# Kernel tuning notes

Hardware: AMD Instinct MI355X
Metric: run time of the kernel (lower is better)

## Reference

```python
"""One inference step (1 trunk layer) of a hybrid causal decoder with Hymba-style parallel head groups.

Layer: x -> x + W_out[ concat( dilated sliding-window attention (3 dilation groups, denominator-weighted),
                               short gated conv mixer ) ]( RMSNorm(x) )
        -> + squared-ReLU MLP( RMSNorm(.) ) ; final RMSNorm.  No positional encoding (NoPE).

Inputs:
  x_prompt        (BATCH, SEQ, D_MODEL)          positions 0..SEQ-1
  x_sample        (DEC_BATCH, DEC_SEQ, D_MODEL)  positions PAST_LEN..PAST_LEN+DEC_SEQ-1
  cache_kv_w128   (DEPTH, DEC_BATCH, min(128, PAST_LEN), 2, HEADS_PER_GROUP, HEAD_DIM)   last rows of K/V (group w=128,d=1)
  cache_kv_w512   (DEPTH, DEC_BATCH, min(512, PAST_LEN), 2, HEADS_PER_GROUP, HEAD_DIM)   (group w=512,d=4)
  cache_kv_w2048  (DEPTH, DEC_BATCH, min(2048, PAST_LEN), 2, HEADS_PER_GROUP, HEAD_DIM)  (group w=2048,d=16)
  state_conv      (DEPTH, DEC_BATCH, CONV_K-1, CONV_CH)  last (width-1) conv input rows (C * h)
  weights: norm_attn_g (DEPTH,D), w_in (DEPTH,D,IN_WIDTH), conv_w (DEPTH,CONV_K,CONV_CH), w_out (DEPTH,MIX_WIDTH,D),
           norm_mlp_g (DEPTH,D), w_up (DEPTH,D,D_FF), w_down (DEPTH,D_FF,D), norm_final_g (D,)

Output tuple:
  (y_prompt        (BATCH, SEQ, D_MODEL),
   y_sample        (DEC_BATCH, DEC_SEQ, D_MODEL),
   new_kv_w128_p   (DEPTH, BATCH, min(128, SEQ), 2, H, HD),
   new_kv_w512_p   (DEPTH, BATCH, min(512, SEQ), 2, H, HD),
   new_kv_w2048_p  (DEPTH, BATCH, min(2048, SEQ), 2, H, HD),
   new_conv_p      (DEPTH, BATCH, CONV_K-1, CONV_CH),
   new_kv_w128_s   (DEPTH, DEC_BATCH, min(128, PAST_LEN+DEC_SEQ), 2, H, HD),
   new_kv_w512_s   (DEPTH, DEC_BATCH, min(512, PAST_LEN+DEC_SEQ), 2, H, HD),
   new_kv_w2048_s  (DEPTH, DEC_BATCH, min(2048, PAST_LEN+DEC_SEQ), 2, H, HD),
   new_conv_s      (DEPTH, DEC_BATCH, CONV_K-1, CONV_CH))
"""
import jax, jax.numpy as jnp
from jax import lax

D_MODEL = 1024
BATCH = 8
SEQ = 8192
DEPTH = 1
DEC_BATCH = 128
DEC_SEQ = 8
PAST_LEN = 8192

WINDOWS = (128, 512, 2048)
DILATIONS = (1, 4, 16)
N_GROUPS = 3
HEADS_PER_GROUP = 4
HEAD_DIM = D_MODEL // 16
GROUP_WIDTH = HEADS_PER_GROUP * HEAD_DIM
ATTN_WIDTH = N_GROUPS * GROUP_WIDTH
CONV_CH = D_MODEL - ATTN_WIDTH
MIX_WIDTH = ATTN_WIDTH + CONV_CH
CONV_K = 3
IN_WIDTH = 3 * ATTN_WIDTH + 3 * CONV_CH
SPLITS = (ATTN_WIDTH, 2 * ATTN_WIDTH, 3 * ATTN_WIDTH,
          3 * ATTN_WIDTH + CONV_CH, 3 * ATTN_WIDTH + 2 * CONV_CH)
D_FF = 4 * D_MODEL
QBLOCK = 128
EPS = 1e-6


def rmsnorm(x, g):
    xf = x.astype(jnp.float32)
    y = xf * lax.rsqrt(jnp.mean(xf * xf, axis=-1, keepdims=True) + EPS)
    return (y * g.astype(jnp.float32)).astype(x.dtype)


def dilated_group_attn(q, k_ctx, v_ctx, q_idx, dilation, n_keys):
    """q: [B,T,H,HD]; k_ctx,v_ctx: [B,N,H,HD]; q_idx: [T] context index of each query.
    Each query reads context rows at distances 0, d, 2d, ..., n_keys-1 times d (gathered by stride).
    Returns output [B,T,H,HD] and log softmax denominator [B,T,H]."""
    idx = q_idx[:, None] - dilation * jnp.arange(n_keys, dtype=jnp.int32)[None, :]
    valid = idx >= 0
    idx = jnp.maximum(idx, 0)
    k_g = jnp.take(k_ctx, idx, axis=1)
    v_g = jnp.take(v_ctx, idx, axis=1)
    s = jnp.einsum("bthd,btkhd->bhtk", q, k_g).astype(jnp.float32) * (HEAD_DIM ** -0.5)
    s = jnp.where(valid[None, None], s, -jnp.inf)
    lse = jax.nn.logsumexp(s, axis=-1)
    p = jnp.exp(s - lse[..., None])
    o = jnp.einsum("bhtk,btkhd->bthd", p.astype(v_ctx.dtype), v_g)
    return o, jnp.transpose(lse, (0, 2, 1))


def attend_groups(q, k_ctxs, v_ctxs, q_idxs):
    """q: [B,T,G,H,HD]. Runs the three (window, dilation) groups and weights each head slot's
    group outputs by their softmax denominators (softmax over groups of log-denominators)."""
    b, t = q.shape[0], q.shape[1]
    outs, lses = [], []
    for g in range(N_GROUPS):
        o, lse = dilated_group_attn(q[:, :, g], k_ctxs[g], v_ctxs[g], q_idxs[g],
                                    DILATIONS[g], WINDOWS[g] // DILATIONS[g] + 1)
        outs.append(o)
        lses.append(lse)
    o = jnp.stack(outs, axis=2)
    lse = jnp.stack(lses, axis=2)
    alpha = jax.nn.softmax(lse, axis=2)
    return (o * alpha[..., None].astype(o.dtype)).reshape(b, t, ATTN_WIDTH)


def mixing_sublayer(xn, kv_pasts, conv_past, w_in, conv_w, w_out, blocked):
    """Parallel head groups: one combined input projection, attention groups + gated conv, one output projection."""
    b, t, _ = xn.shape
    proj = jnp.einsum("btd,de->bte", xn, w_in)
    q, k, v, gate_b, gate_c, h = jnp.split(proj, SPLITS, axis=-1)
    q = q.reshape(b, t, N_GROUPS, HEADS_PER_GROUP, HEAD_DIM)
    k = k.reshape(b, t, N_GROUPS, HEADS_PER_GROUP, HEAD_DIM)
    v = v.reshape(b, t, N_GROUPS, HEADS_PER_GROUP, HEAD_DIM)

    k_ctxs, v_ctxs, q_idxs, new_kv = [], [], [], []
    for g in range(N_GROUPS):
        kv_new = jnp.stack([k[:, :, g], v[:, :, g]], axis=2)
        if kv_pasts is None:
            ctx = kv_new
            base = 0
        else:
            ctx = jnp.concatenate([kv_pasts[g], kv_new], axis=1)
            base = kv_pasts[g].shape[1]
        n_ctx = ctx.shape[1]
        k_ctxs.append(ctx[:, :, 0])
        v_ctxs.append(ctx[:, :, 1])
        q_idxs.append(base + jnp.arange(t, dtype=jnp.int32))
        new_kv.append(ctx[:, n_ctx - min(WINDOWS[g], n_ctx):])

    if blocked:
        def block_fn(start):
            qb = lax.dynamic_slice_in_dim(q, start, QBLOCK, axis=1)
            idx = start + jnp.arange(QBLOCK, dtype=jnp.int32)
            return attend_groups(qb, k_ctxs, v_ctxs, [idx] * N_GROUPS)
        starts = jnp.arange(t // QBLOCK, dtype=jnp.int32) * QBLOCK
        attn = lax.map(block_fn, starts)
        attn = jnp.transpose(attn, (1, 0, 2, 3)).reshape(b, t, ATTN_WIDTH)
    else:
        attn = attend_groups(q, k_ctxs, v_ctxs, q_idxs)

    u = gate_c * h
    past = jnp.zeros((b, CONV_K - 1, CONV_CH), u.dtype) if conv_past is None else conv_past
    cctx = jnp.concatenate([past, u], axis=1)
    y = conv_w[0] * cctx[:, 0:t]
    for j in range(1, CONV_K):
        y = y + conv_w[j] * cctx[:, j:j + t]
    conv_out = gate_b * y
    new_conv = cctx[:, cctx.shape[1] - (CONV_K - 1):]

    mixed = jnp.concatenate([attn, conv_out], axis=-1)
    return jnp.einsum("bte,ed->btd", mixed, w_out), new_kv, new_conv


def squared_relu_mlp(x, w_up, w_down):
    hdn = jnp.square(jax.nn.relu(jnp.einsum("btd,df->btf", x, w_up)))
    return jnp.einsum("btf,fd->btd", hdn, w_down)


def run_trunk(x, kv_caches, conv_state, norm_attn_g, w_in, conv_w, w_out,
              norm_mlp_g, w_up, w_down, norm_final_g, blocked):
    new_kv = [[], [], []]
    new_conv = []
    for l in range(DEPTH):
        kv_pasts = None if kv_caches is None else [c[l] for c in kv_caches]
        cpast = None if conv_state is None else conv_state[l]
        mix, kv_l, conv_l = mixing_sublayer(rmsnorm(x, norm_attn_g[l]), kv_pasts, cpast,
                                            w_in[l], conv_w[l], w_out[l], blocked)
        x = x + mix
        x = x + squared_relu_mlp(rmsnorm(x, norm_mlp_g[l]), w_up[l], w_down[l])
        for g in range(N_GROUPS):
            new_kv[g].append(kv_l[g])
        new_conv.append(conv_l)
    y = rmsnorm(x, norm_final_g)
    return (y, jnp.stack(new_kv[0]), jnp.stack(new_kv[1]), jnp.stack(new_kv[2]), jnp.stack(new_conv))


def setup_inputs(seed: int = 0) -> dict:
    key = jax.random.key(seed)
    ks = jax.random.split(key, 16)
    f32 = jnp.float32
    lens = [min(w, PAST_LEN) for w in WINDOWS]
    return {
        "x_prompt": jax.random.normal(ks[0], (BATCH, SEQ, D_MODEL), f32),
        "x_sample": jax.random.normal(ks[1], (DEC_BATCH, DEC_SEQ, D_MODEL), f32),
        "cache_kv_w128": jax.random.normal(ks[2], (DEPTH, DEC_BATCH, lens[0], 2, HEADS_PER_GROUP, HEAD_DIM), f32),
        "cache_kv_w512": jax.random.normal(ks[3], (DEPTH, DEC_BATCH, lens[1], 2, HEADS_PER_GROUP, HEAD_DIM), f32),
        "cache_kv_w2048": jax.random.normal(ks[4], (DEPTH, DEC_BATCH, lens[2], 2, HEADS_PER_GROUP, HEAD_DIM), f32),
        "state_conv": 0.5 * jax.random.normal(ks[5], (DEPTH, DEC_BATCH, CONV_K - 1, CONV_CH), f32),
        "norm_attn_g": 1.0 + 0.02 * jax.random.normal(ks[6], (DEPTH, D_MODEL), f32),
        "w_in": jax.random.normal(ks[7], (DEPTH, D_MODEL, IN_WIDTH), f32) * D_MODEL ** -0.5,
        "conv_w": jax.random.normal(ks[8], (DEPTH, CONV_K, CONV_CH), f32) * CONV_K ** -0.5,
        "w_out": jax.random.normal(ks[9], (DEPTH, MIX_WIDTH, D_MODEL), f32) * MIX_WIDTH ** -0.5,
        "norm_mlp_g": 1.0 + 0.02 * jax.random.normal(ks[10], (DEPTH, D_MODEL), f32),
        "w_up": jax.random.normal(ks[11], (DEPTH, D_MODEL, D_FF), f32) * D_MODEL ** -0.5,
        "w_down": jax.random.normal(ks[12], (DEPTH, D_FF, D_MODEL), f32) * D_FF ** -0.5,
        "norm_final_g": 1.0 + 0.02 * jax.random.normal(ks[13], (D_MODEL,), f32),
    }


def reference(x_prompt, x_sample, cache_kv_w128, cache_kv_w512, cache_kv_w2048, state_conv,
              norm_attn_g, w_in, conv_w, w_out, norm_mlp_g, w_up, w_down, norm_final_g):
    y_prompt, kv128_p, kv512_p, kv2048_p, conv_p = run_trunk(
        x_prompt, None, None, norm_attn_g, w_in, conv_w, w_out,
        norm_mlp_g, w_up, w_down, norm_final_g, True)
    y_sample, kv128_s, kv512_s, kv2048_s, conv_s = run_trunk(
        x_sample, [cache_kv_w128, cache_kv_w512, cache_kv_w2048], state_conv,
        norm_attn_g, w_in, conv_w, w_out, norm_mlp_g, w_up, w_down, norm_final_g, False)
    return (y_prompt, y_sample, kv128_p, kv512_p, kv2048_p, conv_p,
            kv128_s, kv512_s, kv2048_s, conv_s)
```

## Files before the change

kernel.hip:

```cpp
#include <hip/hip_runtime.h>
#include <cstdio>
#include <cstdint>
#include <hip/hip_cooperative_groups.h>
namespace cg = cooperative_groups;
namespace pg8 {
#define PG8_LAS __attribute__((address_space(3)))
typedef unsigned short bf16_t;
typedef short bf16x8 __attribute__((ext_vector_type(8)));
typedef float f32x4 __attribute__((ext_vector_type(4)));
typedef unsigned u32x4 __attribute__((ext_vector_type(4)));
constexpr int BM = 256, BK = 64, HALF = 128, HTB = HALF * BK * 2  , STAGE_BYTES = 8 * HTB, NXCD = 8, WGM = 8;

__host__ __device__ __forceinline__ int lds_byte(int r, int c) { const int st = (r >> 4) * 2 + (c >> 5), rr = r & 15, cc = c & 31, ob = rr * 64 + cc * 2; return st * 1024 + (ob ^ (((ob >> 9) & 1) << 5)); }
__host__ __device__ __forceinline__ void stage_rc(int b, int& R, int& C) { const int st = b / 1024, sb = b % 1024, swz = sb ^ (((sb >> 9) & 1) << 5); R = (st >> 1) * 16 + swz / 64; C = (st & 1) * 32 + (swz % 64) / 2; }
__host__ __device__ __forceinline__ int perm32(int rho) { const int n = rho >> 4, i = rho & 15; return 8 * (i >> 2) + 4 * n + (i & 3); }

struct Unit { int pm, pn, lin; };
struct Gemm { const bf16_t* A; const bf16_t* Bt; int M, N, K; };

struct StaticOrder {
    int nM, nN, nwg, G, c;
    __host__ __device__ void init(int M, int N, int G_, int c_) { nM = M / BM; nN = N / BM; nwg = nM * nN; G = G_; c = c_; }
    __host__ __device__ bool next(int i, Unit& u) const {
        const long L = (long)i * G + c; if (L >= nwg) return false;
        int wgid = (int)L; { const int q = nwg / NXCD, r = nwg % NXCD, xcd = wgid % NXCD, off = wgid / NXCD; wgid = (xcd < r ? xcd * (q + 1) : r * (q + 1) + (xcd - r) * q) + off; }
        const int nig = WGM * nN, gid = wgid / nig, fm = gid * WGM, gsz = (nM - fm) < WGM ? (nM - fm) : WGM;
        u.pm = fm + ((wgid % nig) % gsz); u.pn = (wgid % nig) / gsz; u.lin = (int)L; return true;
    }
    __device__ __forceinline__ void a_ready(const Unit&) const {}
    __device__ __forceinline__ void done(const Unit&) const {}
};

__device__ __forceinline__ unsigned cvt_pk_bf16(float lo, float hi) { unsigned r; asm volatile("v_cvt_pk_bf16_f32 %0, %1, %2" : "=v"(r) : "v"(lo), "v"(hi)); return r; }
typedef float f32x2 __attribute__((ext_vector_type(2)));
constexpr int NCP = 6, CP_CHUNK = 512 * NCP;
constexpr int CP_C0 = 128 * 5, CP_C1 = 128 * 21, CP_C2 = 128 * 85, CP_NCHUNK = CP_C0 + CP_C1 + CP_C2;
struct CopyJob { const float *s0, *s1, *s2; float *d0, *d1, *d2; int base; };
__device__ __forceinline__ void cp_chunk(const CopyJob& cj, int chunk, const float*& sp, float*& dp, int& so, int& dof) {
    chunk = chunk >= CP_NCHUNK ? CP_NCHUNK - 1 : chunk;
    if (chunk < CP_C0) { const int b = chunk / 5, k = (chunk - b * 5) * CP_CHUNK; sp = cj.s0; dp = cj.d0; so = ((b * 128 + 8) * 128 + k) * 16; dof = (b * 128 * 128 + k) * 16; }
    else if (chunk < CP_C0 + CP_C1) { const int i = chunk - CP_C0, b = i / 21, k = (i - b * 21) * CP_CHUNK; sp = cj.s1; dp = cj.d1; so = ((b * 512 + 8) * 128 + k) * 16; dof = (b * 512 * 128 + k) * 16; }
    else { const int i = chunk - CP_C0 - CP_C1, b = i / 85, k = (i - b * 85) * CP_CHUNK; sp = cj.s2; dp = cj.d2; so = ((b * 2048 + 8) * 128 + k) * 16; dof = (b * 2048 * 128 + k) * 16; }
}
template <int MODE> struct EpiScaleBf16 {
    static constexpr bool PERM = true, AFTER_DRAIN = false;
    bf16_t* O; int ldc; const float* rs; float eps; CopyJob cj;
    __device__ __forceinline__ void operator()(const f32x4 (&acc)[2][2][4][2], const Unit& u, int wr, int wc, int fr, int fq) const {
        const int row0 = u.pm * BM + wr * 64 + fr; const int col0 = u.pn * BM + wc * 32 + 8 * fq;
        float sc[8];
        if (MODE == 0) {
#pragma unroll
            for (int i = 0; i < 8; ++i) sc[i] = rs[row0 + (i >> 2) * HALF + (i & 3) * 16];
        } else {
            f32x4 pv[8];
#pragma unroll
            for (int i = 0; i < 8; ++i) pv[i] = *(const f32x4*)(rs + (size_t)(row0 + (i >> 2) * HALF + (i & 3) * 16) * 16 + 4 * fq);
#pragma unroll
            for (int i = 0; i < 8; ++i) { float ss = (pv[i][0] + pv[i][1]) + (pv[i][2] + pv[i][3]); ss += __shfl_xor(ss, 16); ss += __shfl_xor(ss, 32);
                sc[i] = __builtin_amdgcn_rsqf(ss * (1.0f / 1024.0f) + eps); }
        }
        u32x4 cpa[NCP], cpb[NCP]; const float *spa, *spb; float *dpa, *dpb; int soa, sob, doa, dob;
        { const int ch = __builtin_amdgcn_readfirstlane(2 * (cj.base + u.lin)); cp_chunk(cj, ch, spa, dpa, soa, doa); cp_chunk(cj, ch + 1, spb, dpb, sob, dob); }
        const int toff = threadIdx.x * 16;
        { const __amdgpu_buffer_rsrc_t ra = __builtin_amdgcn_make_buffer_rsrc((void*)spa, 0, 0x7fffffff, 0x00020000), rb = __builtin_amdgcn_make_buffer_rsrc((void*)spb, 0, 0x7fffffff, 0x00020000);
#pragma unroll
          for (int j = 0; j < NCP; ++j) cpa[j] = __builtin_amdgcn_raw_buffer_load_b128(ra, toff, soa + j * 8192, 0);
#pragma unroll
          for (int j = 0; j < NCP; ++j) cpb[j] = __builtin_amdgcn_raw_buffer_load_b128(rb, toff, sob + j * 8192, 0); }
        asm volatile("" ::: "memory");
#pragma unroll
        for (int ai = 0; ai < 2; ++ai)
#pragma unroll
            for (int m = 0; m < 4; ++m) { const int row = row0 + ai * HALF + m * 16; const float s1 = sc[ai * 4 + m];
                bf16_t* rowp = O + (size_t)row * ldc + col0;
#pragma unroll
                for (int bj = 0; bj < 2; ++bj) { f32x4 v0 = acc[ai][bj][m][0] * s1, v1 = acc[ai][bj][m][1] * s1;
                    if (MODE == 1) {
#pragma unroll
                        for (int e = 0; e < 4; ++e) { const float x0 = fmaxf(v0[e], 0.f), x1 = fmaxf(v1[e], 0.f); v0[e] = x0 * x0; v1[e] = x1 * x1; } }
                    u32x4 w; w.x = cvt_pk_bf16(v0[0], v0[1]); w.y = cvt_pk_bf16(v0[2], v0[3]); w.z = cvt_pk_bf16(v1[0], v1[1]); w.w = cvt_pk_bf16(v1[2], v1[3]);
                    *(u32x4*)(rowp + bj * HALF) = w; } }
        asm volatile("" ::: "memory");
        { const __amdgpu_buffer_rsrc_t ra = __builtin_amdgcn_make_buffer_rsrc((void*)dpa, 0, 0x7fffffff, 0x00020000), rb = __builtin_amdgcn_make_buffer_rsrc((void*)dpb, 0, 0x7fffffff, 0x00020000);
#pragma unroll
          for (int j = 0; j < NCP; ++j) __builtin_amdgcn_raw_buffer_store_b128(cpa[j], ra, toff, doa + j * 8192, 0);
#pragma unroll
          for (int j = 0; j < NCP; ++j) __builtin_amdgcn_raw_buffer_store_b128(cpb[j], rb, toff, dob + j * 8192, 0); }
    }
};
template <bool WB> struct EpiRes {
    static constexpr bool PERM = false, AFTER_DRAIN = false;
    const float* base0; const float* base1; int split_row; float* out; bf16_t* xb; float* stats;
    __device__ __forceinline__ void operator()(const f32x4 (&acc)[2][2][4][2], const Unit& u, int wr, int wc, int fr, int fq) const {
        typedef unsigned u32x2v __attribute__((ext_vector_type(2)));
        const int col0 = u.pn * BM + wc * 32 + 4 * fq; const int rt0 = u.pm * BM;
        const float* base = rt0 < split_row ? base0 : base1; const int rsub = rt0 < split_row ? 0 : split_row;
#pragma unroll
        for (int ai = 0; ai < 2; ++ai)
#pragma unroll
            for (int m = 0; m < 4; ++m) { const int r = rt0 + ai * HALF + wr * 64 + m * 16 + fr; const size_t off = (size_t)r * 1024 + col0, offb = (size_t)(r - rsub) * 1024 + col0; float ss = 0.f;
#pragma unroll
                for (int bj = 0; bj < 2; ++bj)
#pragma unroll
                    for (int n = 0; n < 2; ++n) { const f32x4 bs = *(const f32x4*)(base + offb + bj * HALF + n * 16); const f32x4 o = bs + acc[ai][bj][m][n];
                        *(f32x4*)(out + off + bj * HALF + n * 16) = o;
                        if (WB) { u32x2v w; w.x = cvt_pk_bf16(o[0], o[1]); w.y = cvt_pk_bf16(o[2], o[3]); *(u32x2v*)(xb + off + bj * HALF + n * 16) = w; }
                        ss += (o[0] * o[0] + o[1] * o[1]) + (o[2] * o[2] + o[3] * o[3]); }
                ss += __shfl_xor(ss, 16); ss += __shfl_xor(ss, 32);
                if (fq == 0) stats[(size_t)r * 16 + u.pn * 4 + wc] = ss;
                if (m & 1) asm volatile("" ::: "memory"); }
    }
};

template <class Epi, class Sched, bool ALIGN_EPI = false, bool SP2 = false>
__device__ __forceinline__ void gemm_phase(PG8_LAS unsigned char* lds, const Gemm g, const Sched& S, const Epi& E) {
    const int tid = threadIdx.x, wid = __builtin_amdgcn_readfirstlane(tid >> 6), lane = tid & 63, wr = wid >> 2, wc = wid & 3, fr = lane & 15, fq = lane >> 4;
    const int K = g.K, nt = K / BK;
    unsigned voffA[2], voffB[2];
#pragma unroll
    for (int i = 0; i < 2; ++i) { int R, C; stage_rc(tid * 16 + i * 8192, R, C); const int Rb = Epi::PERM ? ((R & ~31) + perm32(R & 31)) : R;
        voffA[i] = (unsigned)(R * K + C) * 2u; voffB[i] = (unsigned)(Rb * K + C) * 2u; }
    const size_t kstep = (size_t)(BK * 2);
    const size_t hstep = (size_t)HALF * K * 2;
    const size_t tstep = 2 * hstep;
    const unsigned ldsw = (unsigned)wid * 1024u;
    const int aoff = lds_byte(wr * 64 + fr, fq * 8), boff = lds_byte(wc * 32 + fr, fq * 8);
#define PG8_SA(b, h) (((b) * 2 + (h)) * HTB)
#define PG8_SB(b, h) ((4 + (b) * 2 + (h)) * HTB)
#define PG8_STAGE(bufoff, gbase, voff) do { _Pragma("unroll") for (int _i = 0; _i < 2; ++_i) \
        __builtin_amdgcn_global_load_lds((const unsigned*)((const char*)(gbase) + (voff)[_i]), (PG8_LAS unsigned*)(lds + (bufoff) + ldsw + _i * 8192), 16, 0, 0); } while (0)
#define PG8_LDA(dst, b, h) do { _Pragma("unroll") for (int m = 0; m < 4; ++m) _Pragma("unroll") for (int k = 0; k < 2; ++k) dst[m][k] = *(const PG8_LAS bf16x8*)(lds + PG8_SA(b, h) + aoff + m * 2048 + k * 1024); } while (0)
#define PG8_LDB(dst, b, h) do { _Pragma("unroll") for (int n = 0; n < 2; ++n) _Pragma("unroll") for (int k = 0; k < 2; ++k) dst[n][k] = *(const PG8_LAS bf16x8*)(lds + PG8_SB(b, h) + boff + n * 2048 + k * 1024); } while (0)
#define PG8_MMA(ai, bj, At, Bt) do { __builtin_amdgcn_s_setprio(1); _Pragma("unroll") for (int m = 0; m < 4; ++m) _Pragma("unroll") for (int n = 0; n < 2; ++n) _Pragma("unroll") for (int k = 0; k < 2; ++k) \
        acc[ai][bj][m][n] = __builtin_amdgcn_mfma_f32_16x16x32_bf16(Bt[n][k], At[m][k], acc[ai][bj][m][n], 0, 0, 0); __builtin_amdgcn_s_setprio(0); } while (0)
#define PG8_WAIT_V(n) asm volatile("s_waitcnt vmcnt(" #n ")" ::: "memory")
#define PG8_WAIT_L(n) asm volatile("s_waitcnt lgkmcnt(" #n ")" ::: "memory")
#define PG8_BAR __builtin_amdgcn_s_barrier()
#define PG8_SCHED __builtin_amdgcn_sched_barrier(0)
    Unit cur, nxt; int ui = 0;
    if (!S.next(0, cur)) return;
    f32x4 acc[2][2][4][2];
#pragma unroll
    for (int a = 0; a < 2; ++a)
#pragma unroll
        for (int b = 0; b < 2; ++b)
#pragma unroll
            for (int m = 0; m < 4; ++m)
#pragma unroll
                for (int n = 0; n < 2; ++n) acc[a][b][m][n] = (f32x4){0.f, 0.f, 0.f, 0.f};
    bf16x8 At[4][2], B0[2][2], B1[2][2];
    const char* cA = (const char*)g.A + (size_t)cur.pm * tstep; const char* cB = (const char*)g.Bt + (size_t)cur.pn * tstep;
    S.a_ready(cur);
    if constexpr (SP2) {
        PG8_STAGE(PG8_SB(0, 0), cB, voffB); PG8_STAGE(PG8_SB(0, 1), cB + hstep, voffB); PG8_STAGE(PG8_SA(0, 0), cA, voffA); PG8_STAGE(PG8_SA(0, 1), cA + hstep, voffA);
        if (wr == 1) PG8_BAR;
        PG8_WAIT_V(2); PG8_BAR;
        PG8_STAGE(PG8_SB(1, 0), cB + kstep, voffB); PG8_STAGE(PG8_SA(1, 0), cA + kstep, voffA); PG8_STAGE(PG8_SB(1, 1), cB + hstep + kstep, voffB);
        PG8_WAIT_V(6); PG8_BAR;
    } else {
        PG8_STAGE(PG8_SB(0, 0), cB, voffB); PG8_STAGE(PG8_SA(0, 0), cA, voffA); PG8_STAGE(PG8_SB(0, 1), cB + hstep, voffB); PG8_STAGE(PG8_SA(0, 1), cA + hstep, voffA);
        if (wr == 1) PG8_BAR;
        PG8_WAIT_V(4); PG8_BAR;
        PG8_STAGE(PG8_SB(1, 0), cB + kstep, voffB); PG8_STAGE(PG8_SA(1, 0), cA + kstep, voffA); PG8_STAGE(PG8_SB(1, 1), cB + hstep + kstep, voffB);
        PG8_WAIT_V(6); PG8_BAR;
    }
    for (;;) {
        const bool has_next = S.next(ui + 1, nxt);
        const char* nA = has_next ? (const char*)g.A + (size_t)nxt.pm * tstep : cA; const char* nB = has_next ? (const char*)g.Bt + (size_t)nxt.pn * tstep : cB;
        for (int t = 0; t < nt; t += 2) {
            const bool last = (t == nt - 2);
            const char* a1 = cA + (size_t)(t + 1) * kstep;
            const char* a2 = last ? nA : cA + (size_t)(t + 2) * kstep; const char* b2 = last ? nB : cB + (size_t)(t + 2) * kstep;
            const char* a3 = a2 + kstep; const char* b3 = b2 + kstep;
            if (last && has_next) S.a_ready(nxt);
            if constexpr (SP2) {
            PG8_LDB(B0, 0, 0); PG8_LDB(B1, 0, 1); PG8_SCHED; PG8_LDA(At, 0, 0); PG8_STAGE(PG8_SA(1, 1), a1 + hstep, voffA);
            PG8_WAIT_V(8); PG8_WAIT_L(0); PG8_BAR; PG8_MMA(0, 0, At, B0); PG8_MMA(0, 1, At, B1); PG8_BAR; PG8_SCHED;
            PG8_LDA(At, 0, 1); PG8_STAGE(PG8_SB(0, 0), b2, voffB); PG8_STAGE(PG8_SB(0, 1), b2 + hstep, voffB); PG8_STAGE(PG8_SA(0, 0), a2, voffA);
            PG8_WAIT_V(8); PG8_WAIT_L(0); PG8_BAR; PG8_MMA(1, 0, At, B0); PG8_MMA(1, 1, At, B1); PG8_BAR; PG8_SCHED;
            PG8_LDB(B0, 1, 0); PG8_LDB(B1, 1, 1); PG8_SCHED; PG8_LDA(At, 1, 0); PG8_STAGE(PG8_SA(0, 1), a2 + hstep, voffA);
            PG8_WAIT_V(8); PG8_WAIT_L(0); PG8_BAR; PG8_MMA(0, 0, At, B0); PG8_MMA(0, 1, At, B1); PG8_BAR; PG8_SCHED;
            PG8_LDA(At, 1, 1); PG8_STAGE(PG8_SB(1, 0), b3, voffB); PG8_STAGE(PG8_SB(1, 1), b3 + hstep, voffB); PG8_STAGE(PG8_SA(1, 0), a3, voffA);
            PG8_WAIT_V(8); PG8_WAIT_L(0); PG8_BAR; PG8_MMA(1, 0, At, B0); PG8_MMA(1, 1, At, B1); PG8_BAR; PG8_SCHED;
            } else {
            PG8_LDB(B0, 0, 0); PG8_SCHED; PG8_LDA(At, 0, 0); PG8_STAGE(PG8_SA(1, 1), a1 + hstep, voffA);
            PG8_WAIT_L(8); PG8_BAR; PG8_WAIT_L(0); PG8_MMA(0, 0, At, B0); PG8_BAR; PG8_SCHED;
            PG8_LDB(B1, 0, 1); PG8_STAGE(PG8_SB(0, 0), b2, voffB);
            PG8_BAR; PG8_WAIT_L(0); PG8_MMA(0, 1, At, B1); PG8_BAR;
            PG8_LDA(At, 0, 1); PG8_STAGE(PG8_SA(0, 0), a2, voffA);
            PG8_BAR; PG8_WAIT_L(0); PG8_MMA(1, 0, At, B0); PG8_BAR; PG8_SCHED;
            PG8_STAGE(PG8_SB(0, 1), b2 + hstep, voffB);
            PG8_WAIT_V(6); PG8_BAR; PG8_MMA(1, 1, At, B1); PG8_BAR;
            PG8_LDB(B0, 1, 0); PG8_SCHED; PG8_LDA(At, 1, 0); PG8_STAGE(PG8_SA(0, 1), a2 + hstep, voffA);
            PG8_WAIT_L(8); PG8_BAR; PG8_WAIT_L(0); PG8_MMA(0, 0, At, B0); PG8_BAR; PG8_SCHED;
            PG8_LDB(B1, 1, 1); PG8_STAGE(PG8_SB(1, 0), b3, voffB);
            PG8_BAR; PG8_WAIT_L(0); PG8_MMA(0, 1, At, B1); PG8_BAR;
            PG8_LDA(At, 1, 1); PG8_STAGE(PG8_SA(1, 0), a3, voffA);
            PG8_BAR; PG8_WAIT_L(0); PG8_MMA(1, 0, At, B0); PG8_BAR; PG8_SCHED;
            PG8_STAGE(PG8_SB(1, 1), b3 + hstep, voffB);
            PG8_WAIT_V(6); PG8_BAR; PG8_MMA(1, 1, At, B1); PG8_BAR;
            }
        }
        if constexpr (ALIGN_EPI) { if (wr == 0) PG8_BAR; }
        if constexpr (!Epi::AFTER_DRAIN) { E(acc, cur, wr, wc, fr, fq); S.done(cur); }
        if (!has_next) break;
#pragma unroll
        for (int a = 0; a < 2; ++a)
#pragma unroll
            for (int b = 0; b < 2; ++b)
#pragma unroll
                for (int m = 0; m < 4; ++m)
#pragma unroll
                    for (int n = 0; n < 2; ++n) acc[a][b][m][n] = (f32x4){0.f, 0.f, 0.f, 0.f};
        cur = nxt; cA = nA; cB = nB; ++ui;
        if constexpr (ALIGN_EPI) { if (wr == 1) PG8_BAR; }
    }
    PG8_WAIT_V(0);
    if constexpr (!ALIGN_EPI) { if (wr == 0) PG8_BAR; }
    PG8_BAR;
    if constexpr (Epi::AFTER_DRAIN) { E.fused(acc, cur, wr, wc, fr, fq, lds, wid, lane); S.done(cur); }
#undef PG8_SA
#undef PG8_SB
#undef PG8_STAGE
#undef PG8_LDA
#undef PG8_LDB
#undef PG8_MMA
#undef PG8_WAIT_V
#undef PG8_WAIT_L
#undef PG8_BAR
#undef PG8_SCHED
}
}
#ifndef PG8_SP2
#define PG8_SP2 true
#endif
#ifndef PG8_ALIGN
#define PG8_ALIGN true
#endif
#ifndef PROBE_REP
#define PROBE_REP -1
#endif
#ifndef MK_N_LAUNCHES
#define MK_N_LAUNCHES 1
#endif

constexpr int D = 1024, FF = 4096, NIN = 3072;
constexpr int MP = 8 * 8192, MS = 128 * 8, M = MP + MS;
constexpr int TP = 8192;
constexpr float EPS = 1e-6f;
constexpr int NWAVES = 8;
#define GAS __attribute__((address_space(1)))
#define LAS __attribute__((address_space(3)))
typedef unsigned short bf16;
typedef unsigned v4u __attribute__((ext_vector_type(4)));
typedef unsigned v2u __attribute__((ext_vector_type(2)));
typedef float f32x4 __attribute__((ext_vector_type(4)));
typedef short bf16x8 __attribute__((ext_vector_type(8)));
typedef short s16x4 __attribute__((ext_vector_type(4)));
typedef float f32x16 __attribute__((ext_vector_type(16)));

constexpr size_t MiB = 1u << 20;
constexpr size_t WS_WIN = 0, WS_WOUT = 6 * MiB, WS_WUP = 8 * MiB, WS_WDN = 16 * MiB;
constexpr size_t WS_RSTD0 = 24 * MiB;
constexpr size_t WS_ST1 = 25 * MiB, WS_ST2 = 30 * MiB;
constexpr size_t WS_LSE = 35 * MiB;
constexpr size_t WS_XB = 40 * MiB;
constexpr size_t WS_PROJ = 172 * MiB;
constexpr size_t WS_MIX = 564 * MiB;
constexpr size_t WS_HB = 696 * MiB;
constexpr size_t WS_END = 1220 * MiB;
static_assert(WS_XB + (size_t)M * D * 2 <= WS_PROJ && WS_PROJ + (size_t)M * NIN * 2 <= WS_MIX && WS_MIX + (size_t)M * D * 2 <= WS_HB && WS_HB + (size_t)M * FF * 2 <= WS_END, "d_ws map");
static_assert(WS_ST1 + (size_t)M * 64 <= WS_ST2 && WS_ST2 + (size_t)M * 64 <= WS_LSE && WS_LSE + (size_t)M * 48 <= WS_XB, "d_ws map 2");

constexpr size_t O_Y = 0;
constexpr size_t O_KVP0 = (size_t)M * D;
constexpr size_t O_KVP1 = O_KVP0 + 8ull * 128 * 512;
constexpr size_t O_KVP2 = O_KVP1 + 8ull * 512 * 512;
constexpr size_t O_CVP = O_KVP2 + 8ull * 2048 * 512;
constexpr size_t O_KVS0 = O_CVP + 8ull * 2 * 256;
constexpr size_t O_KVS1 = O_KVS0 + 128ull * 128 * 512;
constexpr size_t O_KVS2 = O_KVS1 + 128ull * 512 * 512;
constexpr size_t O_CVS = O_KVS2 + 128ull * 2048 * 512;
constexpr size_t O_END = O_CVS + 128ull * 2 * 256;

constexpr int LDS_BYTES = 147456;

__device__ __forceinline__ unsigned f2bf(float f) { unsigned u = __builtin_bit_cast(unsigned, f); return (u + 0x7fffu + ((u >> 16) & 1u)) >> 16; }
__device__ __forceinline__ unsigned pk2(float lo, float hi) { return f2bf(lo) | (f2bf(hi) << 16); }
__device__ __forceinline__ float bflo(unsigned w) { return __builtin_bit_cast(float, w << 16); }
__device__ __forceinline__ float bfhi(unsigned w) { return __builtin_bit_cast(float, w & 0xffff0000u); }
__device__ __forceinline__ float wave_sum(float v) {
#pragma unroll
    for (int o = 1; o < 64; o <<= 1) v += __shfl_xor(v, o);
    return v;
}

__device__ __forceinline__ const float* pick3(int g, const float* a, const float* b, const float* c) { return g == 0 ? a : (g == 1 ? b : c); }
struct Frame {
    LAS unsigned char* lds;
    int tid, lane, wave, vcu, G;
    const float *xp, *xs, *c0, *c1, *c2, *sconv, *g_attn, *w_in, *conv_w, *w_out, *g_mlp, *w_up, *w_down, *g_fin;
    float* out;
    bf16 *Win_t, *Wout_t, *Wup_t, *Wdn_t, *XB, *PROJ, *MIX, *HB;
    float *RSTD0, *ST1, *ST2, *LSE;
};

__device__ __forceinline__ void p0_transpose_item(const float* W, const float* gk, int K, int N, bf16* WT, LAS float* scr, int item, int lane) {
    const int nblk = N / 32, kb = item / nblk, nb = item % nblk, k0 = 64 * kb, n0 = 32 * nb;
#pragma unroll 8
    for (int i = 0; i < 32; ++i) { const int kk = 2 * i + (lane >> 5); float v = W[(size_t)(k0 + kk) * N + n0 + (lane & 31)]; if (gk) v *= gk[k0 + kk]; scr[kk * 33 + (lane & 31)] = v; }
    asm volatile("s_waitcnt lgkmcnt(0)" ::: "memory");
    const int c = lane & 7;
#pragma unroll
    for (int j = 0; j < 4; ++j) { const int n = (lane >> 3) + 8 * j; const LAS float* s = scr + (8 * c) * 33 + n;
        v4u o; o.x = pk2(s[0 * 33], s[1 * 33]); o.y = pk2(s[2 * 33], s[3 * 33]); o.z = pk2(s[4 * 33], s[5 * 33]); o.w = pk2(s[6 * 33], s[7 * 33]);
        *(v4u*)(WT + (size_t)(n0 + n) * K + k0 + 8 * c) = o; }
    asm volatile("s_waitcnt lgkmcnt(0)" ::: "memory");
}
__device__ __forceinline__ void p0_prologue(Frame& F) {
    LAS float* scr = (LAS float*)(F.lds + F.wave * 16384);
    const int gw = F.vcu * NWAVES + F.wave, NGW = F.G * NWAVES;
    constexpr int I_IN = (D / 64) * (NIN / 32), I_O = (D / 64) * (D / 32), I_UP = (D / 64) * (FF / 32), I_DN = (FF / 64) * (D / 32);
    constexpr int NITEMS = I_IN + I_O + I_UP + I_DN;
    for (int it = gw; it < NITEMS; it += NGW) {
        int r = it;
        if (r < I_IN) { p0_transpose_item(F.w_in, F.g_attn, D, NIN, F.Win_t, scr, r, F.lane); continue; } r -= I_IN;
        if (r < I_O) { p0_transpose_item(F.w_out, nullptr, D, D, F.Wout_t, scr, r, F.lane); continue; } r -= I_O;
        if (r < I_UP) { p0_transpose_item(F.w_up, F.g_mlp, D, FF, F.Wup_t, scr, r, F.lane); continue; } r -= I_UP;
        p0_transpose_item(F.w_down, nullptr, FF, D, F.Wdn_t, scr, r, F.lane);
    }
    for (int m = gw; m < M; m += NGW) {
        const float* xrow = m < MP ? F.xp + (size_t)m * D : F.xs + (size_t)(m - MP) * D;
        const f32x4* xr = (const f32x4*)xrow + F.lane;
        f32x4 v[4]; float s = 0.f;
#pragma unroll
        for (int j = 0; j < 4; ++j) { v[j] = xr[64 * j]; s += (v[j].x * v[j].x + v[j].y * v[j].y) + (v[j].z * v[j].z + v[j].w * v[j].w); }
        s = wave_sum(s);
        v2u* o8 = (v2u*)(F.XB + (size_t)m * D) + F.lane;
#pragma unroll
        for (int j = 0; j < 4; ++j) { v2u w; w.x = pk2(v[j].x, v[j].y); w.y = pk2(v[j].z, v[j].w); o8[64 * j] = w; }
        if (F.lane == 0) F.RSTD0[m] = __builtin_amdgcn_rsqf(s * (1.0f / D) + EPS);
    }
}

namespace att {
constexpr int VP = 144;
constexpr float C2 = 0.125f * 1.4426950408889634f;
__device__ __forceinline__ int crow(int r, int hi) { return (r & 3) + 8 * (r >> 2) + 4 * hi; }
__device__ __forceinline__ s16x4 vtr(const LAS unsigned char* p) { return __builtin_bit_cast(s16x4, __builtin_amdgcn_ds_read_tr16_b64_v4i16((LAS s16x4*)p)); }
__device__ __forceinline__ unsigned cvtpk(float lo, float hi) { typedef float f2 __attribute__((ext_vector_type(2))); typedef __bf16 b2 __attribute__((ext_vector_type(2))); f2 v = {lo, hi}; b2 b = __builtin_convertvector(v, b2); return __builtin_bit_cast(unsigned, b); }

__device__ __forceinline__ void prompt_unit(const bf16* __restrict__ proj, bf16* __restrict__ mixed, float* __restrict__ lse, LAS unsigned char* lds, int b, int g, int h, int r, int c) {
    const int tid = threadIdx.x, lane = tid & 63, wid = __builtin_amdgcn_readfirstlane(tid >> 6), a = lane & 31, hi = lane >> 5;
    const int s = 2 * g, i0 = c * 256;
    const size_t rowb = (size_t)b * TP;
    const int colq = g * 256 + h * 64, colk = 768 + colq, colv = 1536 + colq;
    __syncthreads();
#pragma unroll
    for (int i = 0; i < 6; ++i) {
        const int id = tid + 512 * i, kk = id >> 3, ch = id & 7; int ii = i0 - 128 + kk; ii = ii < 0 ? 0 : ii;
        const v4u v = *(const v4u*)(proj + (rowb + ((size_t)ii << s) + r) * NIN + colv + ch * 8);
        *(LAS v4u*)(lds + kk * VP + ch * 16) = v;
    }
    const int qs = i0 + 32 * wid;
    bf16x8 qf[4];
    { const bf16* qp = proj + (rowb + ((size_t)(qs + a) << s) + r) * NIN + colq + hi * 8;
#pragma unroll
      for (int d0 = 0; d0 < 4; ++d0) qf[d0] = *(const bf16x8*)(qp + d0 * 16); }
    f32x16 S[5];
#pragma unroll
    for (int kb = 0; kb < 5; ++kb) {
        int ii = qs - 128 + 32 * kb + a; ii = ii < 0 ? 0 : ii;
        const bf16* kp = proj + (rowb + ((size_t)ii << s) + r) * NIN + colk + hi * 8;
        bf16x8 kf[4];
#pragma unroll
        for (int d0 = 0; d0 < 4; ++d0) kf[d0] = *(const bf16x8*)(kp + d0 * 16);
        f32x16 acc = {};
#pragma unroll
        for (int d0 = 0; d0 < 4; ++d0) acc = __builtin_amdgcn_mfma_f32_32x32x16_bf16(kf[d0], qf[d0], acc, 0, 0, 0);
        S[kb] = acc;
    }
    float mx = -INFINITY;
#pragma unroll
    for (int kb = 0; kb < 5; ++kb)
#pragma unroll
        for (int rr = 0; rr < 16; ++rr) { const int key = crow(rr, hi), ii = qs - 128 + 32 * kb + key;
            bool valid = ii >= 0; if (kb == 0) valid = valid && (key >= a); if (kb == 4) valid = valid && (key <= a);
            const float v = valid ? S[kb][rr] * C2 : -INFINITY; S[kb][rr] = v; mx = fmaxf(mx, v); }
    mx = fmaxf(mx, __shfl_xor(mx, 32));
    float l = 0.f;
#pragma unroll
    for (int kb = 0; kb < 5; ++kb)
#pragma unroll
        for (int rr = 0; rr < 16; ++rr) { const float p = __builtin_amdgcn_exp2f(S[kb][rr] - mx); S[kb][rr] = p; l += p; }
    l += __shfl_xor(l, 32);
    __syncthreads();
    f32x16 o[2]; o[0] = f32x16{}; o[1] = f32x16{};
    const LAS unsigned char* vbase = lds + (32 * wid + 4 * hi + ((lane & 15) >> 2)) * VP + (16 * ((lane >> 4) & 1) + 4 * (lane & 3)) * 2;
#pragma unroll
    for (int kb = 0; kb < 5; ++kb)
#pragma unroll
        for (int st = 0; st < 2; ++st) {
            v4u pw; pw.x = cvtpk(S[kb][8 * st + 0], S[kb][8 * st + 1]); pw.y = cvtpk(S[kb][8 * st + 2], S[kb][8 * st + 3]); pw.z = cvtpk(S[kb][8 * st + 4], S[kb][8 * st + 5]); pw.w = cvtpk(S[kb][8 * st + 6], S[kb][8 * st + 7]);
            const bf16x8 pa = __builtin_bit_cast(bf16x8, pw);
#pragma unroll
            for (int cc = 0; cc < 2; ++cc) {
                const s16x4 lo = vtr(vbase + (32 * kb + 16 * st) * VP + cc * 64), hh = vtr(vbase + (32 * kb + 16 * st + 8) * VP + cc * 64);
                const bf16x8 vf = (bf16x8){lo[0], lo[1], lo[2], lo[3], hh[0], hh[1], hh[2], hh[3]};
                o[cc] = __builtin_amdgcn_mfma_f32_32x32x16_bf16(pa, vf, o[cc], 0, 0, 0);
            }
        }
    const float linv = 1.0f / l;
#pragma unroll
    for (int rr = 0; rr < 16; ++rr) { const int q = crow(rr, hi); const float li = __shfl(linv, q);
        bf16* op = mixed + (rowb + ((size_t)(qs + q) << s) + r) * D + colq + a;
        op[0] = (bf16)f2bf(o[0][rr] * li); op[32] = (bf16)f2bf(o[1][rr] * li); }
    if (hi == 0) lse[(rowb + ((size_t)(qs + a) << s) + r) * 12 + g * 4 + h] = mx + __builtin_amdgcn_logf(l);
}

__device__ __forceinline__ f32x4 kv_fetch(const float* __restrict__ cache, const bf16* __restrict__ proj, int W, int b, int idx, int sel, int g, int h, int c) {
    if (idx >= W) { const v2u w = *(const v2u*)(proj + (size_t)(MP + b * 8 + (idx - W)) * NIN + 768 + sel * 768 + g * 256 + h * 64 + 4 * c); return (f32x4){bflo(w.x), bfhi(w.x), bflo(w.y), bfhi(w.y)}; }
    return *(const f32x4*)(cache + (((size_t)b * W + idx) * 2 + sel) * 256 + h * 64 + 4 * c);
}
__device__ __forceinline__ void sample_task(Frame& F, int task) {
    const int t = task & 7, h = (task >> 3) & 3, bg = task >> 5, g = bg % 3, b = bg / 3;
    const int lane = F.lane, rg = lane >> 4, c = lane & 15;
    const int W = 128 << (2 * g), d = 1 << (2 * g);
    const float* cache = pick3(g, F.c0, F.c1, F.c2);
    const size_t qrow = (size_t)MP + b * 8 + t;
    f32x4 q; { const v2u w = *(const v2u*)(F.PROJ + qrow * NIN + g * 256 + h * 64 + 4 * c); q = (f32x4){bflo(w.x), bfhi(w.x), bflo(w.y), bfhi(w.y)}; }
    float sc[33];
#pragma unroll
    for (int i0 = 0; i0 < 33; i0 += 11) {
        f32x4 kv[11];
#pragma unroll
        for (int i = 0; i < 11; ++i) { int j = 4 * (i0 + i) + rg; j = j > 128 ? 128 : j; kv[i] = kv_fetch(cache, F.PROJ, W, b, W + t - d * j, 0, g, h, c); }
#pragma unroll
        for (int i = 0; i < 11; ++i) { float p = (kv[i][0] * q[0] + kv[i][1] * q[1]) + (kv[i][2] * q[2] + kv[i][3] * q[3]);
            p += __shfl_xor(p, 1); p += __shfl_xor(p, 2); p += __shfl_xor(p, 4); p += __shfl_xor(p, 8);
            const int j = 4 * (i0 + i) + rg; sc[i0 + i] = j <= 128 ? p * C2 : -INFINITY; }
    }
    float mx = sc[0];
#pragma unroll
    for (int i = 1; i < 33; ++i) mx = fmaxf(mx, sc[i]);
    mx = fmaxf(mx, __shfl_xor(mx, 16)); mx = fmaxf(mx, __shfl_xor(mx, 32));
    float l = 0.f;
#pragma unroll
    for (int i = 0; i < 33; ++i) { sc[i] = __builtin_amdgcn_exp2f(sc[i] - mx); l += sc[i]; }
    l += __shfl_xor(l, 16); l += __shfl_xor(l, 32);
    f32x4 o = {0.f, 0.f, 0.f, 0.f};
#pragma unroll
    for (int i0 = 0; i0 < 33; i0 += 11) {
        f32x4 kv[11];
#pragma unroll
        for (int i = 0; i < 11; ++i) { int j = 4 * (i0 + i) + rg; j = j > 128 ? 128 : j; kv[i] = kv_fetch(cache, F.PROJ, W, b, W + t - d * j, 1, g, h, c); }
#pragma unroll
        for (int i = 0; i < 11; ++i) o += kv[i] * sc[i0 + i];
    }
#pragma unroll
    for (int e = 0; e < 4; ++e) { float v = o[e]; v += __shfl_xor(v, 16); v += __shfl_xor(v, 32); o[e] = v; }
    const float li = 1.0f / l;
    if (rg == 0) { v2u w; w.x = pk2(o[0] * li, o[1] * li); w.y = pk2(o[2] * li, o[3] * li); *(v2u*)(F.MIX + qrow * D + g * 256 + h * 64 + 4 * c) = w; }
    if (lane == 0) F.LSE[qrow * 12 + g * 4 + h] = mx + __builtin_amdgcn_logf(l);
}
}

__device__ __forceinline__ void unpack8(const v4u w, float (&f)[8]) { f[0] = bflo(w.x); f[1] = bfhi(w.x); f[2] = bflo(w.y); f[3] = bfhi(w.y); f[4] = bflo(w.z); f[5] = bfhi(w.z); f[6] = bflo(w.w); f[7] = bfhi(w.w); }
__device__ __forceinline__ void conv_u(const bf16* proj, size_t row, int ch, float (&u)[8]) {
    float cf[8], hf[8]; unpack8(*(const v4u*)(proj + row * NIN + 2560 + 8 * ch), cf); unpack8(*(const v4u*)(proj + row * NIN + 2816 + 8 * ch), hf);
#pragma unroll
    for (int e = 0; e < 8; ++e) u[e] = cf[e] * hf[e];
}
__device__ __forceinline__ void ld8f(const float* p, float (&u)[8]) { const f32x4 a = *(const f32x4*)p, b = *(const f32x4*)(p + 4); u[0] = a[0]; u[1] = a[1]; u[2] = a[2]; u[3] = a[3]; u[4] = b[0]; u[5] = b[1]; u[6] = b[2]; u[7] = b[3]; }

__device__ __forceinline__ void p2_mixers(Frame& F) {
    const int gt = F.vcu * (NWAVES * 64) + F.tid, NGT = F.G * NWAVES * 64;
    for (int u = F.vcu; u < 8 * 12 * 32; u += F.G) {
        const int sub = u & 31, bgh = u >> 5, h = bgh & 3, g = (bgh >> 2) % 3, b = bgh / 12;
        const int cpc = 32 >> (2 * g), r = sub / cpc, c = sub % cpc;
        att::prompt_unit(F.PROJ, F.MIX, F.LSE, F.lds, b, g, h, r, c);
    }
    for (int task = F.vcu * NWAVES + F.wave; task < 128 * 12 * 8; task += F.G * NWAVES) att::sample_task(F, task);
    for (int it = gt; it < M * 32; it += NGT) {
        const int row = it >> 5, ch = it & 31;
        int t, b; const bool smp = row >= MP; if (smp) { const int rs = row - MP; b = rs >> 3; t = rs & 7; } else { b = row >> 13; t = row & (TP - 1); }
        float u0[8], u1[8], u2[8], bg[8], w0[8], w1[8], w2[8];
        conv_u(F.PROJ, row, ch, u0);
        if (t >= 1) conv_u(F.PROJ, row - 1, ch, u1); else if (smp) ld8f(F.sconv + ((size_t)b * 2 + 1) * 256 + 8 * ch, u1); else {
#pragma unroll
            for (int e = 0; e < 8; ++e) u1[e] = 0.f; }
        if (t >= 2) conv_u(F.PROJ, row - 2, ch, u2); else if (smp) ld8f(F.sconv + ((size_t)b * 2 + t) * 256 + 8 * ch, u2); else {
#pragma unroll
            for (int e = 0; e < 8; ++e) u2[e] = 0.f; }
        unpack8(*(const v4u*)(F.PROJ + (size_t)row * NIN + 2304 + 8 * ch), bg);
        ld8f(F.conv_w + 8 * ch, w0); ld8f(F.conv_w + 256 + 8 * ch, w1); ld8f(F.conv_w + 512 + 8 * ch, w2);
        float y[8];
#pragma unroll
        for (int e = 0; e < 8; ++e) y[e] = bg[e] * (w0[e] * u2[e] + w1[e] * u1[e] + w2[e] * u0[e]);
        v4u o; o.x = pk2(y[0], y[1]); o.y = pk2(y[2], y[3]); o.z = pk2(y[4], y[5]); o.w = pk2(y[6], y[7]);
        *(v4u*)(F.MIX + (size_t)row * D + 768 + 8 * ch) = o;
    }
    for (int g = 0; g < 3; ++g) {
        const int W = 128 << (2 * g); float* dst = F.out + (g == 0 ? O_KVP0 : (g == 1 ? O_KVP1 : O_KVP2));
        for (int it = gt; it < 8 * W * 64; it += NGT) { const int ch = it & 31, sel = (it >> 5) & 1, br = it >> 6, rr = br % W, b = br / W;
            float f[8]; unpack8(*(const v4u*)(F.PROJ + ((size_t)b * TP + TP - W + rr) * NIN + 768 + sel * 768 + g * 256 + 8 * ch), f);
            float* o = dst + (size_t)it * 8; *(f32x4*)o = (f32x4){f[0], f[1], f[2], f[3]}; *(f32x4*)(o + 4) = (f32x4){f[4], f[5], f[6], f[7]}; }
        float* dsts = F.out + (g == 0 ? O_KVS0 : (g == 1 ? O_KVS1 : O_KVS2));
        for (int it = gt; it < 128 * 8 * 64; it += NGT) { const int ch = it & 31, sel = (it >> 5) & 1, bt = it >> 6, t = bt & 7, b = bt >> 3;
            float f[8]; unpack8(*(const v4u*)(F.PROJ + ((size_t)MP + b * 8 + t) * NIN + 768 + sel * 768 + g * 256 + 8 * ch), f);
            float* o = dsts + (((size_t)b * W + (W - 8 + t)) * 2 + sel) * 256 + 8 * ch; *(f32x4*)o = (f32x4){f[0], f[1], f[2], f[3]}; *(f32x4*)(o + 4) = (f32x4){f[4], f[5], f[6], f[7]}; }
    }
    for (int it = gt; it < 8 * 2 * 32; it += NGT) { const int ch = it & 31, j = (it >> 5) & 1, b = it >> 6; float u[8]; conv_u(F.PROJ, (size_t)b * TP + TP - 2 + j, ch, u);
        float* o = F.out + O_CVP + (size_t)it * 8; *(f32x4*)o = (f32x4){u[0], u[1], u[2], u[3]}; *(f32x4*)(o + 4) = (f32x4){u[4], u[5], u[6], u[7]}; }
    for (int it = gt; it < 128 * 2 * 32; it += NGT) { const int ch = it & 31, j = (it >> 5) & 1, b = it >> 6; float u[8]; conv_u(F.PROJ, (size_t)MP + b * 8 + 6 + j, ch, u);
        float* o = F.out + O_CVS + (size_t)it * 8; *(f32x4*)o = (f32x4){u[0], u[1], u[2], u[3]}; *(f32x4*)(o + 4) = (f32x4){u[4], u[5], u[6], u[7]}; }
}
__device__ __forceinline__ void p2b_alpha(Frame& F) {
    const int gt = F.vcu * (NWAVES * 64) + F.tid, NGT = F.G * NWAVES * 64;
    for (int it = gt; it < M * 32; it += NGT) { const int row = it >> 5, h = (it >> 3) & 3, ch = it & 7;
        const float l0 = F.LSE[(size_t)row * 12 + h], l1 = F.LSE[(size_t)row * 12 + 4 + h], l2 = F.LSE[(size_t)row * 12 + 8 + h];
        const float mx = fmaxf(l0, fmaxf(l1, l2)); const float e0 = __builtin_amdgcn_exp2f(l0 - mx), e1 = __builtin_amdgcn_exp2f(l1 - mx), e2 = __builtin_amdgcn_exp2f(l2 - mx);
        const float inv = 1.0f / (e0 + e1 + e2); const float al[3] = {e0 * inv, e1 * inv, e2 * inv};
#pragma unroll
        for (int g = 0; g < 3; ++g) { v4u* p = (v4u*)(F.MIX + (size_t)row * D + g * 256 + h * 64 + 8 * ch); float f[8]; unpack8(*p, f);
            v4u o; o.x = pk2(f[0] * al[g], f[1] * al[g]); o.y = pk2(f[2] * al[g], f[3] * al[g]); o.z = pk2(f[4] * al[g], f[5] * al[g]); o.w = pk2(f[6] * al[g], f[7] * al[g]); *p = o; }
    }
}
__device__ __forceinline__ void p6_final(Frame& F) {
    const int gw = F.vcu * NWAVES + F.wave, NGW = F.G * NWAVES;
    f32x4 gf[4];
#pragma unroll
    for (int j = 0; j < 4; ++j) gf[j] = ((const f32x4*)F.g_fin)[F.lane + 64 * j];
    for (int m = gw; m < M; m += NGW) {
        const float sp = F.lane < 16 ? F.ST2[(size_t)m * 16 + F.lane] : 0.f;
        float ss = sp; ss += __shfl_xor(ss, 1); ss += __shfl_xor(ss, 2); ss += __shfl_xor(ss, 4); ss += __shfl_xor(ss, 8);
        ss = __shfl(ss, 0);
        const float rstd = __builtin_amdgcn_rsqf(ss * (1.0f / D) + EPS);
        f32x4* xr = (f32x4*)(F.out + (size_t)m * D) + F.lane;
#pragma unroll
        for (int j = 0; j < 4; ++j) { const f32x4 v = xr[64 * j]; xr[64 * j] = v * rstd * gf[j]; }
    }
}

struct Args { const float* in[14]; float* out; unsigned char* ws; int ph_lo, ph_hi; };
__global__ void __launch_bounds__(NWAVES * 64, 2) mega_fwd(Args args) {
    extern __shared__ __attribute__((aligned(16))) unsigned char lds[];
    cg::grid_group grid = cg::this_grid();
    Frame F;
    F.lds = (LAS unsigned char*)lds;
    F.tid = threadIdx.x; F.lane = F.tid & 63; F.wave = __builtin_amdgcn_readfirstlane(F.tid >> 6);
    F.G = gridDim.x; { const int bx = blockIdx.x; F.vcu = (F.G % 8 == 0) ? (bx % 8) * (F.G / 8) + bx / 8 : bx; }
    unsigned char* ws = args.ws;
    F.xp = args.in[0]; F.xs = args.in[1]; F.c0 = args.in[2]; F.c1 = args.in[3]; F.c2 = args.in[4]; F.sconv = args.in[5]; F.g_attn = args.in[6]; F.w_in = args.in[7];
    F.conv_w = args.in[8]; F.w_out = args.in[9]; F.g_mlp = args.in[10]; F.w_up = args.in[11]; F.w_down = args.in[12]; F.g_fin = args.in[13]; F.out = args.out;
    F.Win_t = (bf16*)(ws + WS_WIN); F.Wout_t = (bf16*)(ws + WS_WOUT); F.Wup_t = (bf16*)(ws + WS_WUP); F.Wdn_t = (bf16*)(ws + WS_WDN);
    F.XB = (bf16*)(ws + WS_XB); F.PROJ = (bf16*)(ws + WS_PROJ); F.MIX = (bf16*)(ws + WS_MIX); F.HB = (bf16*)(ws + WS_HB);
    F.RSTD0 = (float*)(ws + WS_RSTD0); F.ST1 = (float*)(ws + WS_ST1); F.ST2 = (float*)(ws + WS_ST2); F.LSE = (float*)(ws + WS_LSE);
    const int lo = args.ph_lo, hi = args.ph_hi;
#define IN(k) (lo <= (k) && (k) < hi)
#define SEAM(k) do { if (IN(k) && IN((k) + 1)) grid.sync(); } while (0)

    if (IN(0)) { p0_prologue(F); if (PROBE_REP == 0) p0_prologue(F); }
    SEAM(0);
    if (IN(1)) {
        pg8::Gemm g{F.XB, F.Win_t, M, NIN, D}; pg8::StaticOrder S; S.init(M, NIN, F.G, (int)blockIdx.x);
        pg8::EpiScaleBf16<0> E{F.PROJ, NIN, F.RSTD0, EPS, pg8::CopyJob{F.c0, F.c1, F.c2, F.out + O_KVS0, F.out + O_KVS1, F.out + O_KVS2, 0}};
        pg8::gemm_phase<pg8::EpiScaleBf16<0>, pg8::StaticOrder, PG8_ALIGN, PG8_SP2>(F.lds, g, S, E);
        if (PROBE_REP == 1) { __syncthreads(); pg8::gemm_phase<pg8::EpiScaleBf16<0>, pg8::StaticOrder, PG8_ALIGN, PG8_SP2>(F.lds, g, S, E); }
    }
    SEAM(1);
    if (IN(2)) { p2_mixers(F); if (PROBE_REP == 2) { __syncthreads(); p2_mixers(F); } }
    SEAM(2);
    if (IN(3)) p2b_alpha(F);
    SEAM(3);
    if (IN(4)) {
        pg8::Gemm g{F.MIX, F.Wout_t, M, D, D}; pg8::StaticOrder S; S.init(M, D, F.G, (int)blockIdx.x);
        pg8::EpiRes<true> E{F.xp, F.xs, MP, F.out, F.XB, F.ST1};
        pg8::gemm_phase<pg8::EpiRes<true>, pg8::StaticOrder, PG8_ALIGN, PG8_SP2>(F.lds, g, S, E);
    }
    SEAM(4);
    if (IN(5)) {
        pg8::Gemm g{F.XB, F.Wup_t, M, FF, D}; pg8::StaticOrder S; S.init(M, FF, F.G, (int)blockIdx.x);
        pg8::EpiScaleBf16<1> E{F.HB, FF, F.ST1, EPS, pg8::CopyJob{F.c0, F.c1, F.c2, F.out + O_KVS0, F.out + O_KVS1, F.out + O_KVS2, (M / 256) * (NIN / 256)}};
        pg8::gemm_phase<pg8::EpiScaleBf16<1>, pg8::StaticOrder, PG8_ALIGN, PG8_SP2>(F.lds, g, S, E);
    }
    SEAM(5);
    if (IN(6)) {
        pg8::Gemm g{F.HB, F.Wdn_t, M, D, FF}; pg8::StaticOrder S; S.init(M, D, F.G, (int)blockIdx.x);
        pg8::EpiRes<false> E{F.out, F.out, 1 << 30, F.out, nullptr, F.ST2};
        pg8::gemm_phase<pg8::EpiRes<false>, pg8::StaticOrder, PG8_ALIGN, PG8_SP2>(F.lds, g, S, E);
    }
    SEAM(6);
    if (IN(7)) p6_final(F);
#undef IN
#undef SEAM
}

extern "C" void kernel_launch(void* const* d_in, const int* in_sizes, int n_in, void* d_out, int out_size, void* d_ws, size_t ws_size, hipStream_t stream) {
    static int grid = 0;
    if (grid == 0) {
        if (n_in != 14 || in_sizes[0] != MP * D || (size_t)out_size != O_END || ws_size < WS_END) { fprintf(stderr, "kernel_launch: unexpected shapes (n_in %d, in0 %d, out %d, ws %zu); nothing launched\n", n_in, n_in > 0 ? in_sizes[0] : -1, out_size, ws_size); grid = -1; return; }
        int dev = 0, cus = 0, per_cu = 0;
        if (hipGetDevice(&dev) != hipSuccess || hipDeviceGetAttribute(&cus, hipDeviceAttributeMultiprocessorCount, dev) != hipSuccess) { grid = -1; return; }
        if (hipFuncSetAttribute((const void*)mega_fwd, hipFuncAttributeMaxDynamicSharedMemorySize, LDS_BYTES) != hipSuccess) { fprintf(stderr, "kernel_launch: hipFuncSetAttribute failed\n"); grid = -1; return; }
        if (hipOccupancyMaxActiveBlocksPerMultiprocessor(&per_cu, (const void*)mega_fwd, NWAVES * 64, LDS_BYTES) != hipSuccess || per_cu < 1) { fprintf(stderr, "kernel_launch: occupancy query failed (%d)\n", per_cu); (void)hipGetLastError(); grid = -1; return; }
        grid = cus;
    }
    if (grid < 0) return;
    Args a{};
    for (int i = 0; i < 14; ++i) a.in[i] = (const float*)d_in[i];
    a.out = (float*)d_out; a.ws = (unsigned char*)d_ws;
    if (MK_N_LAUNCHES == 1) {
        a.ph_lo = 0; a.ph_hi = 8;
        void* kargs[] = {&a};
        const hipError_t e = hipLaunchCooperativeKernel((const void*)mega_fwd, dim3(grid), dim3(NWAVES * 64), kargs, LDS_BYTES, stream);
        if (e != hipSuccess) fprintf(stderr, "kernel_launch: cooperative launch failed: %s (grid %d)\n", hipGetErrorString(e), grid);
    } else {
        for (int p = 0; p < 8; ++p) { a.ph_lo = p; a.ph_hi = p + 1; hipLaunchKernelGGL(mega_fwd, dim3(grid), dim3(NWAVES * 64), LDS_BYTES, stream, a); }
    }
}
```

Baseline: 2.579 ms.

## Restructure mixer phase: per-wave prompt attention tiles, buffer loads, batched elementwise passes

The prompt sliding-window attention moves from block-wide units with __syncthreads to per-wave 32-query tiles. Each tile stages Q, K and V through a private swizzled LDS region using raw buffer loads, and writes its output back coalesced through LDS. Sample decode attention issues all 33 K rows and then all V rows up front using buffer loads, replacing the earlier chunked fetches. The RMSNorm prologue, alpha combine, KV copy and final norm loops are batched four rows or items per iteration to raise memory-level parallelism, and hardware bf16 conversion replaces manual rounding. LDS grows and register pressure rises, which may hurt occupancy, and mask and repeat probe knobs are added.

```diff
diff --git a/kernel.hip b/kernel.hip
--- a/kernel.hip
+++ b/kernel.hip
@@ -240,6 +240,18 @@
 #ifndef PROBE_REP
 #define PROBE_REP -1
 #endif
+#ifndef REP_A
+#define REP_A 1
+#endif
+#ifndef REP_B
+#define REP_B 1
+#endif
+#ifndef REP_C
+#define REP_C 1
+#endif
+#ifndef PROBE_P2MASK
+#define PROBE_P2MASK 0
+#endif
 #ifndef MK_N_LAUNCHES
 #define MK_N_LAUNCHES 1
 #endif
@@ -283,7 +295,7 @@
 constexpr size_t O_CVS = O_KVS2 + 128ull * 2048 * 512;
 constexpr size_t O_END = O_CVS + 128ull * 2 * 256;
 
-constexpr int LDS_BYTES = 147456;
+constexpr int LDS_BYTES = 163840;
 
 __device__ __forceinline__ unsigned f2bf(float f) { unsigned u = __builtin_bit_cast(unsigned, f); return (u + 0x7fffu + ((u >> 16) & 1u)) >> 16; }
 __device__ __forceinline__ unsigned pk2(float lo, float hi) { return f2bf(lo) | (f2bf(hi) << 16); }
@@ -295,6 +307,7 @@
     return v;
 }
 
+__device__ __forceinline__ unsigned att_cvtpk(float lo, float hi) { typedef float f2 __attribute__((ext_vector_type(2))); typedef __bf16 b2 __attribute__((ext_vector_type(2))); f2 v = {lo, hi}; b2 b = __builtin_convertvector(v, b2); return __builtin_bit_cast(unsigned, b); }
 __device__ __forceinline__ const float* pick3(int g, const float* a, const float* b, const float* c) { return g == 0 ? a : (g == 1 ? b : c); }
 struct Frame {
     LAS unsigned char* lds;
@@ -329,80 +342,97 @@
         if (r < I_UP) { p0_transpose_item(F.w_up, F.g_mlp, D, FF, F.Wup_t, scr, r, F.lane); continue; } r -= I_UP;
         p0_transpose_item(F.w_down, nullptr, FF, D, F.Wdn_t, scr, r, F.lane);
     }
-    for (int m = gw; m < M; m += NGW) {
-        const float* xrow = m < MP ? F.xp + (size_t)m * D : F.xs + (size_t)(m - MP) * D;
-        const f32x4* xr = (const f32x4*)xrow + F.lane;
-        f32x4 v[4]; float s = 0.f;
-#pragma unroll
-        for (int j = 0; j < 4; ++j) { v[j] = xr[64 * j]; s += (v[j].x * v[j].x + v[j].y * v[j].y) + (v[j].z * v[j].z + v[j].w * v[j].w); }
-        s = wave_sum(s);
-        v2u* o8 = (v2u*)(F.XB + (size_t)m * D) + F.lane;
-#pragma unroll
-        for (int j = 0; j < 4; ++j) { v2u w; w.x = pk2(v[j].x, v[j].y); w.y = pk2(v[j].z, v[j].w); o8[64 * j] = w; }
-        if (F.lane == 0) F.RSTD0[m] = __builtin_amdgcn_rsqf(s * (1.0f / D) + EPS);
+    for (int m0 = gw * 4; m0 < M; m0 += NGW * 4) {
+        const float* xrow = m0 < MP ? F.xp + (size_t)m0 * D : F.xs + (size_t)(m0 - MP) * D;
+        f32x4 v[4][4]; float s[4];
+#pragma unroll
+        for (int r = 0; r < 4; ++r)
+#pragma unroll
+            for (int j = 0; j < 4; ++j) v[r][j] = ((const f32x4*)(xrow + (size_t)r * D))[F.lane + 64 * j];
+#pragma unroll
+        for (int r = 0; r < 4; ++r) { float t = 0.f;
+#pragma unroll
+            for (int j = 0; j < 4; ++j) t += (v[r][j].x * v[r][j].x + v[r][j].y * v[r][j].y) + (v[r][j].z * v[r][j].z + v[r][j].w * v[r][j].w);
+            s[r] = wave_sum(t); }
+#pragma unroll
+        for (int r = 0; r < 4; ++r) { v2u* o8 = (v2u*)(F.XB + (size_t)(m0 + r) * D) + F.lane;
+#pragma unroll
+            for (int j = 0; j < 4; ++j) { v2u w; w.x = att_cvtpk(v[r][j].x, v[r][j].y); w.y = att_cvtpk(v[r][j].z, v[r][j].w); o8[64 * j] = w; }
+            if (F.lane == 0) F.RSTD0[m0 + r] = __builtin_amdgcn_rsqf(s[r] * (1.0f / D) + EPS); }
     }
 }
 
 namespace att {
-constexpr int VP = 144;
+constexpr int VP = 128;
+constexpr int WTILE = 160 * VP;
 constexpr float C2 = 0.125f * 1.4426950408889634f;
+typedef __amdgpu_buffer_rsrc_t rsrc_t;
+__device__ __forceinline__ rsrc_t mk_rsrc(const void* p) { return __builtin_amdgcn_make_buffer_rsrc((void*)p, 0, 0x7fffffff, 0x00020000); }
+__device__ __forceinline__ v4u bld16(rsrc_t r, int voff, int soff) { return __builtin_amdgcn_raw_buffer_load_b128(r, voff, soff, 0); }
+__device__ __forceinline__ v2u bld8(rsrc_t r, int voff, int soff) { return __builtin_amdgcn_raw_buffer_load_b64(r, voff, soff, 0); }
 __device__ __forceinline__ int crow(int r, int hi) { return (r & 3) + 8 * (r >> 2) + 4 * hi; }
 __device__ __forceinline__ s16x4 vtr(const LAS unsigned char* p) { return __builtin_bit_cast(s16x4, __builtin_amdgcn_ds_read_tr16_b64_v4i16((LAS s16x4*)p)); }
 __device__ __forceinline__ unsigned cvtpk(float lo, float hi) { typedef float f2 __attribute__((ext_vector_type(2))); typedef __bf16 b2 __attribute__((ext_vector_type(2))); f2 v = {lo, hi}; b2 b = __builtin_convertvector(v, b2); return __builtin_bit_cast(unsigned, b); }
 
-__device__ __forceinline__ void prompt_unit(const bf16* __restrict__ proj, bf16* __restrict__ mixed, float* __restrict__ lse, LAS unsigned char* lds, int b, int g, int h, int r, int c) {
-    const int tid = threadIdx.x, lane = tid & 63, wid = __builtin_amdgcn_readfirstlane(tid >> 6), a = lane & 31, hi = lane >> 5;
-    const int s = 2 * g, i0 = c * 256;
-    const size_t rowb = (size_t)b * TP;
-    const int colq = g * 256 + h * 64, colk = 768 + colq, colv = 1536 + colq;
-    __syncthreads();
-#pragma unroll
-    for (int i = 0; i < 6; ++i) {
-        const int id = tid + 512 * i, kk = id >> 3, ch = id & 7; int ii = i0 - 128 + kk; ii = ii < 0 ? 0 : ii;
-        const v4u v = *(const v4u*)(proj + (rowb + ((size_t)ii << s) + r) * NIN + colv + ch * 8);
-        *(LAS v4u*)(lds + kk * VP + ch * 16) = v;
-    }
-    const int qs = i0 + 32 * wid;
+__device__ __forceinline__ void prompt_tile(const rsrc_t rp, bf16* __restrict__ mixed, float* __restrict__ lse, LAS unsigned char* wl, int b, int g, int h, int r, int j, int lane) {
+    const int a = lane & 31, hi = lane >> 5, s = 2 * g, qs = 32 * j, rowb = b * TP, colq = g * 256 + h * 64, l8 = lane >> 3, c8 = lane & 7;
+    constexpr int RB = NIN * 2;
+    const int vo = (rowb + (l8 << s) + r) * RB + colq * 2 + c8 * 16;
+    v4u qraw[4], kraw[20], va[12], vb[8];
+#pragma unroll
+    for (int i = 0; i < 4; ++i) qraw[i] = bld16(rp, vo, ((qs + 8 * i) << s) * RB);
+#pragma unroll
+    for (int i = 0; i < 20; ++i) { int ii = qs - 128 + 8 * i; ii = ii < 0 ? 0 : ii;
+        kraw[i] = bld16(rp, vo + 768 * 2, (ii << s) * RB); }
+    const int wsw = l8 * VP + ((c8 ^ l8) * 16), rsw = a * VP;
+#pragma unroll
+    for (int i = 0; i < 4; ++i) *(LAS v4u*)(wl + 8 * i * VP + wsw) = qraw[i];
     bf16x8 qf[4];
-    { const bf16* qp = proj + (rowb + ((size_t)(qs + a) << s) + r) * NIN + colq + hi * 8;
-#pragma unroll
-      for (int d0 = 0; d0 < 4; ++d0) qf[d0] = *(const bf16x8*)(qp + d0 * 16); }
+#pragma unroll
+    for (int d0 = 0; d0 < 4; ++d0) qf[d0] = *(const LAS bf16x8*)(wl + rsw + (((2 * d0 + hi) ^ (a & 7)) * 16));
+#pragma unroll
+    for (int i = 0; i < 20; ++i) *(LAS v4u*)(wl + 8 * i * VP + wsw) = kraw[i];
+    asm volatile("" ::: "memory");
+#pragma unroll
+    for (int i = 0; i < 12; ++i) { int ii = qs - 128 + 8 * i; ii = ii < 0 ? 0 : ii; va[i] = bld16(rp, vo + 1536 * 2, (ii << s) * RB); }
     f32x16 S[5];
 #pragma unroll
+    for (int kb = 0; kb < 5; ++kb) { f32x16 acc = {};
+#pragma unroll
+        for (int d0 = 0; d0 < 4; ++d0) { const bf16x8 kf = *(const LAS bf16x8*)(wl + 32 * kb * VP + rsw + (((2 * d0 + hi) ^ (a & 7)) * 16)); acc = __builtin_amdgcn_mfma_f32_32x32x16_bf16(kf, qf[d0], acc, 0, 0, 0); }
+        S[kb] = acc; }
+    float mr = -INFINITY; float bias[5];
+#pragma unroll
+    for (int kb = 0; kb < 5; ++kb) { const bool bv = (qs - 128 + 32 * kb) >= 0; bias[kb] = bv ? 0.f : -INFINITY; float bm = -INFINITY;
+#pragma unroll
+        for (int rr = 0; rr < 16; ++rr) { const int key = crow(rr, hi); float v = S[kb][rr];
+            if (kb == 0) { v = key >= a ? v : -INFINITY; S[kb][rr] = v; } if (kb == 4) { v = key <= a ? v : -INFINITY; S[kb][rr] = v; }
+            bm = fmaxf(bm, v); }
+        mr = bv ? fmaxf(mr, bm) : mr; }
+    mr = fmaxf(mr, __shfl_xor(mr, 32));
+    const float mxs = mr * C2;
+    float l = 0.f; v4u pw[5][2];
+#pragma unroll
+    for (int kb = 0; kb < 5; ++kb) { const float nb = bias[kb] - mxs; float p[16];
+#pragma unroll
+        for (int rr = 0; rr < 16; ++rr) { p[rr] = __builtin_amdgcn_exp2f(__builtin_fmaf(S[kb][rr], C2, nb)); l += p[rr]; }
+#pragma unroll
+        for (int st = 0; st < 2; ++st) { pw[kb][st].x = cvtpk(p[8 * st + 0], p[8 * st + 1]); pw[kb][st].y = cvtpk(p[8 * st + 2], p[8 * st + 3]); pw[kb][st].z = cvtpk(p[8 * st + 4], p[8 * st + 5]); pw[kb][st].w = cvtpk(p[8 * st + 6], p[8 * st + 7]); } }
+    l += __shfl_xor(l, 32);
+#pragma unroll
+    for (int i = 0; i < 8; ++i) { int ii = qs - 32 + 8 * i; ii = ii < 0 ? 0 : ii; vb[i] = bld16(rp, vo + 1536 * 2, (ii << s) * RB); }
+#pragma unroll
+    for (int i = 0; i < 12; ++i) *(LAS v4u*)(wl + (8 * i + l8) * VP + c8 * 16) = va[i];
+    f32x16 o[2]; o[0] = f32x16{}; o[1] = f32x16{};
+    const LAS unsigned char* vbase = wl + (4 * hi + ((lane & 15) >> 2)) * VP + (16 * ((lane >> 4) & 1) + 4 * (lane & 3)) * 2;
+#pragma unroll
     for (int kb = 0; kb < 5; ++kb) {
-        int ii = qs - 128 + 32 * kb + a; ii = ii < 0 ? 0 : ii;
-        const bf16* kp = proj + (rowb + ((size_t)ii << s) + r) * NIN + colk + hi * 8;
-        bf16x8 kf[4];
-#pragma unroll
-        for (int d0 = 0; d0 < 4; ++d0) kf[d0] = *(const bf16x8*)(kp + d0 * 16);
-        f32x16 acc = {};
-#pragma unroll
-        for (int d0 = 0; d0 < 4; ++d0) acc = __builtin_amdgcn_mfma_f32_32x32x16_bf16(kf[d0], qf[d0], acc, 0, 0, 0);
-        S[kb] = acc;
-    }
-    float mx = -INFINITY;
-#pragma unroll
-    for (int kb = 0; kb < 5; ++kb)
-#pragma unroll
-        for (int rr = 0; rr < 16; ++rr) { const int key = crow(rr, hi), ii = qs - 128 + 32 * kb + key;
-            bool valid = ii >= 0; if (kb == 0) valid = valid && (key >= a); if (kb == 4) valid = valid && (key <= a);
-            const float v = valid ? S[kb][rr] * C2 : -INFINITY; S[kb][rr] = v; mx = fmaxf(mx, v); }
-    mx = fmaxf(mx, __shfl_xor(mx, 32));
-    float l = 0.f;
-#pragma unroll
-    for (int kb = 0; kb < 5; ++kb)
-#pragma unroll
-        for (int rr = 0; rr < 16; ++rr) { const float p = __builtin_amdgcn_exp2f(S[kb][rr] - mx); S[kb][rr] = p; l += p; }
-    l += __shfl_xor(l, 32);
-    __syncthreads();
-    f32x16 o[2]; o[0] = f32x16{}; o[1] = f32x16{};
-    const LAS unsigned char* vbase = lds + (32 * wid + 4 * hi + ((lane & 15) >> 2)) * VP + (16 * ((lane >> 4) & 1) + 4 * (lane & 3)) * 2;
-#pragma unroll
-    for (int kb = 0; kb < 5; ++kb)
+        if (kb == 3) {
+#pragma unroll
+            for (int i = 0; i < 8; ++i) *(LAS v4u*)(wl + (96 + 8 * i + l8) * VP + c8 * 16) = vb[i]; }
 #pragma unroll
         for (int st = 0; st < 2; ++st) {
-            v4u pw; pw.x = cvtpk(S[kb][8 * st + 0], S[kb][8 * st + 1]); pw.y = cvtpk(S[kb][8 * st + 2], S[kb][8 * st + 3]); pw.z = cvtpk(S[kb][8 * st + 4], S[kb][8 * st + 5]); pw.w = cvtpk(S[kb][8 * st + 6], S[kb][8 * st + 7]);
-            const bf16x8 pa = __builtin_bit_cast(bf16x8, pw);
+            const bf16x8 pa = __builtin_bit_cast(bf16x8, pw[kb][st]);
 #pragma unroll
             for (int cc = 0; cc < 2; ++cc) {
                 const s16x4 lo = vtr(vbase + (32 * kb + 16 * st) * VP + cc * 64), hh = vtr(vbase + (32 * kb + 16 * st + 8) * VP + cc * 64);
@@ -410,36 +440,41 @@
                 o[cc] = __builtin_amdgcn_mfma_f32_32x32x16_bf16(pa, vf, o[cc], 0, 0, 0);
             }
         }
+    }
     const float linv = 1.0f / l;
 #pragma unroll
     for (int rr = 0; rr < 16; ++rr) { const int q = crow(rr, hi); const float li = __shfl(linv, q);
-        bf16* op = mixed + (rowb + ((size_t)(qs + q) << s) + r) * D + colq + a;
-        op[0] = (bf16)f2bf(o[0][rr] * li); op[32] = (bf16)f2bf(o[1][rr] * li); }
-    if (hi == 0) lse[(rowb + ((size_t)(qs + a) << s) + r) * 12 + g * 4 + h] = mx + __builtin_amdgcn_logf(l);
-}
-
-__device__ __forceinline__ f32x4 kv_fetch(const float* __restrict__ cache, const bf16* __restrict__ proj, int W, int b, int idx, int sel, int g, int h, int c) {
-    if (idx >= W) { const v2u w = *(const v2u*)(proj + (size_t)(MP + b * 8 + (idx - W)) * NIN + 768 + sel * 768 + g * 256 + h * 64 + 4 * c); return (f32x4){bflo(w.x), bfhi(w.x), bflo(w.y), bfhi(w.y)}; }
-    return *(const f32x4*)(cache + (((size_t)b * W + idx) * 2 + sel) * 256 + h * 64 + 4 * c);
-}
-__device__ __forceinline__ void sample_task(Frame& F, int task) {
+        const unsigned w = cvtpk(o[0][rr] * li, o[1][rr] * li); LAS bf16* op = (LAS bf16*)(wl + q * VP) + a; op[0] = (bf16)(w & 0xffffu); op[32] = (bf16)(w >> 16); }
+#pragma unroll
+    for (int i = 0; i < 4; ++i) { const v4u ov = *(const LAS v4u*)(wl + (8 * i + l8) * VP + c8 * 16);
+        *(v4u*)(mixed + (size_t)(rowb + ((qs + 8 * i + l8) << s) + r) * D + colq + c8 * 8) = ov; }
+    if (hi == 0) lse[(size_t)(rowb + ((qs + a) << s) + r) * 12 + g * 4 + h] = mxs + __builtin_amdgcn_logf(l);
+}
+
+__device__ __forceinline__ f32x4 kv_row(const rsrc_t rc, const rsrc_t rp, bool maybe_new, int W, int b, int idx, int sel, int g, int h, int c) {
+    if (maybe_new) { const bool nw = idx >= W; const int idc = nw ? W - 1 : idx;
+        const f32x4 cv = __builtin_bit_cast(f32x4, bld16(rc, ((b * W + idc) * 2 + sel) * 1024 + (h * 64 + 4 * c) * 4, 0));
+        const v2u pw = bld8(rp, (MP + b * 8 + (nw ? idx - W : 0)) * (NIN * 2) + (768 + sel * 768 + g * 256 + h * 64 + 4 * c) * 2, 0);
+        const f32x4 pv = {bflo(pw.x), bfhi(pw.x), bflo(pw.y), bfhi(pw.y)};
+        return nw ? pv : cv; }
+    return __builtin_bit_cast(f32x4, bld16(rc, ((b * W + idx) * 2 + sel) * 1024 + (h * 64 + 4 * c) * 4, 0));
+}
+__device__ __forceinline__ void sample_task(Frame& F, const rsrc_t rp, int task, const int lane) {
     const int t = task & 7, h = (task >> 3) & 3, bg = task >> 5, g = bg % 3, b = bg / 3;
-    const int lane = F.lane, rg = lane >> 4, c = lane & 15;
-    const int W = 128 << (2 * g), d = 1 << (2 * g);
-    const float* cache = pick3(g, F.c0, F.c1, F.c2);
-    const size_t qrow = (size_t)MP + b * 8 + t;
-    f32x4 q; { const v2u w = *(const v2u*)(F.PROJ + qrow * NIN + g * 256 + h * 64 + 4 * c); q = (f32x4){bflo(w.x), bfhi(w.x), bflo(w.y), bfhi(w.y)}; }
-    float sc[33];
-#pragma unroll
-    for (int i0 = 0; i0 < 33; i0 += 11) {
-        f32x4 kv[11];
-#pragma unroll
-        for (int i = 0; i < 11; ++i) { int j = 4 * (i0 + i) + rg; j = j > 128 ? 128 : j; kv[i] = kv_fetch(cache, F.PROJ, W, b, W + t - d * j, 0, g, h, c); }
-#pragma unroll
-        for (int i = 0; i < 11; ++i) { float p = (kv[i][0] * q[0] + kv[i][1] * q[1]) + (kv[i][2] * q[2] + kv[i][3] * q[3]);
-            p += __shfl_xor(p, 1); p += __shfl_xor(p, 2); p += __shfl_xor(p, 4); p += __shfl_xor(p, 8);
-            const int j = 4 * (i0 + i) + rg; sc[i0 + i] = j <= 128 ? p * C2 : -INFINITY; }
-    }
+    const int rg = lane >> 4, c = lane & 15;
+    const int W = 128 << (2 * g), sh = 2 * g;
+    const rsrc_t rc = mk_rsrc(pick3(g, F.c0, F.c1, F.c2));
+    const int qrow = MP + b * 8 + t;
+    f32x4 q; { const v2u w = bld8(rp, qrow * (NIN * 2) + (g * 256 + h * 64 + 4 * c) * 2, 0); q = (f32x4){bflo(w.x), bfhi(w.x), bflo(w.y), bfhi(w.y)}; }
+    f32x4 kv[33]; float sc[33];
+#pragma unroll
+    for (int i = 0; i < 33; ++i) { int j = 4 * i + rg; j = j > 128 ? 128 : j; kv[i] = kv_row(rc, rp, i < 2, W, b, W + t - (j << sh), 0, g, h, c); }
+#pragma unroll
+    for (int i = 0; i < 33; ++i) { float p = (kv[i][0] * q[0] + kv[i][1] * q[1]) + (kv[i][2] * q[2] + kv[i][3] * q[3]);
+        p += __shfl_xor(p, 1); p += __shfl_xor(p, 2); p += __shfl_xor(p, 4); p += __shfl_xor(p, 8);
+        sc[i] = (4 * i + rg) <= 128 ? p * C2 : -INFINITY; }
+#pragma unroll
+    for (int i = 0; i < 33; ++i) { int j = 4 * i + rg; j = j > 128 ? 128 : j; kv[i] = kv_row(rc, rp, i < 2, W, b, W + t - (j << sh), 1, g, h, c); }
     float mx = sc[0];
 #pragma unroll
     for (int i = 1; i < 33; ++i) mx = fmaxf(mx, sc[i]);
@@ -450,18 +485,12 @@
     l += __shfl_xor(l, 16); l += __shfl_xor(l, 32);
     f32x4 o = {0.f, 0.f, 0.f, 0.f};
 #pragma unroll
-    for (int i0 = 0; i0 < 33; i0 += 11) {
-        f32x4 kv[11];
-#pragma unroll
-        for (int i = 0; i < 11; ++i) { int j = 4 * (i0 + i) + rg; j = j > 128 ? 128 : j; kv[i] = kv_fetch(cache, F.PROJ, W, b, W + t - d * j, 1, g, h, c); }
-#pragma unroll
-        for (int i = 0; i < 11; ++i) o += kv[i] * sc[i0 + i];
-    }
+    for (int i = 0; i < 33; ++i) o += kv[i] * sc[i];
 #pragma unroll
     for (int e = 0; e < 4; ++e) { float v = o[e]; v += __shfl_xor(v, 16); v += __shfl_xor(v, 32); o[e] = v; }
     const float li = 1.0f / l;
-    if (rg == 0) { v2u w; w.x = pk2(o[0] * li, o[1] * li); w.y = pk2(o[2] * li, o[3] * li); *(v2u*)(F.MIX + qrow * D + g * 256 + h * 64 + 4 * c) = w; }
-    if (lane == 0) F.LSE[qrow * 12 + g * 4 + h] = mx + __builtin_amdgcn_logf(l);
+    if (rg == 0) { v2u w; w.x = cvtpk(o[0] * li, o[1] * li); w.y = cvtpk(o[2] * li, o[3] * li); *(v2u*)(F.MIX + (size_t)qrow * D + g * 256 + h * 64 + 4 * c) = w; }
+    if (lane == 0) F.LSE[(size_t)qrow * 12 + g * 4 + h] = mx + __builtin_amdgcn_logf(l);
 }
 }
 
@@ -473,38 +502,51 @@
 }
 __device__ __forceinline__ void ld8f(const float* p, float (&u)[8]) { const f32x4 a = *(const f32x4*)p, b = *(const f32x4*)(p + 4); u[0] = a[0]; u[1] = a[1]; u[2] = a[2]; u[3] = a[3]; u[4] = b[0]; u[5] = b[1]; u[6] = b[2]; u[7] = b[3]; }
 
-__device__ __forceinline__ void p2_mixers(Frame& F) {
-    const int gt = F.vcu * (NWAVES * 64) + F.tid, NGT = F.G * NWAVES * 64;
-    for (int u = F.vcu; u < 8 * 12 * 32; u += F.G) {
-        const int sub = u & 31, bgh = u >> 5, h = bgh & 3, g = (bgh >> 2) % 3, b = bgh / 12;
-        const int cpc = 32 >> (2 * g), r = sub / cpc, c = sub % cpc;
-        att::prompt_unit(F.PROJ, F.MIX, F.LSE, F.lds, b, g, h, r, c);
-    }
-    for (int task = F.vcu * NWAVES + F.wave; task < 128 * 12 * 8; task += F.G * NWAVES) att::sample_task(F, task);
-    for (int it = gt; it < M * 32; it += NGT) {
-        const int row = it >> 5, ch = it & 31;
-        int t, b; const bool smp = row >= MP; if (smp) { const int rs = row - MP; b = rs >> 3; t = rs & 7; } else { b = row >> 13; t = row & (TP - 1); }
-        float u0[8], u1[8], u2[8], bg[8], w0[8], w1[8], w2[8];
-        conv_u(F.PROJ, row, ch, u0);
-        if (t >= 1) conv_u(F.PROJ, row - 1, ch, u1); else if (smp) ld8f(F.sconv + ((size_t)b * 2 + 1) * 256 + 8 * ch, u1); else {
-#pragma unroll
-            for (int e = 0; e < 8; ++e) u1[e] = 0.f; }
-        if (t >= 2) conv_u(F.PROJ, row - 2, ch, u2); else if (smp) ld8f(F.sconv + ((size_t)b * 2 + t) * 256 + 8 * ch, u2); else {
-#pragma unroll
-            for (int e = 0; e < 8; ++e) u2[e] = 0.f; }
-        unpack8(*(const v4u*)(F.PROJ + (size_t)row * NIN + 2304 + 8 * ch), bg);
-        ld8f(F.conv_w + 8 * ch, w0); ld8f(F.conv_w + 256 + 8 * ch, w1); ld8f(F.conv_w + 512 + 8 * ch, w2);
-        float y[8];
-#pragma unroll
-        for (int e = 0; e < 8; ++e) y[e] = bg[e] * (w0[e] * u2[e] + w1[e] * u1[e] + w2[e] * u0[e]);
-        v4u o; o.x = pk2(y[0], y[1]); o.y = pk2(y[2], y[3]); o.z = pk2(y[4], y[5]); o.w = pk2(y[6], y[7]);
-        *(v4u*)(F.MIX + (size_t)row * D + 768 + 8 * ch) = o;
-    }
-    for (int g = 0; g < 3; ++g) {
+__device__ __forceinline__ void p2_mixers(Frame& F, const int mask) {
+    int tid_ = F.tid; asm volatile("" : "+v"(tid_));
+    const int lane_ = tid_ & 63;
+    const int gt = F.vcu * (NWAVES * 64) + tid_, NGT = F.G * NWAVES * 64;
+    const int gw = F.vcu * NWAVES + F.wave, NGW = F.G * NWAVES;
+    const att::rsrc_t rp = att::mk_rsrc(F.PROJ);
+    if (mask & 1) { LAS unsigned char* wl = F.lds + F.wave * att::WTILE;
+      for (int T_ = gw; T_ < 8 * 12 * 256 * REP_A; T_ += NGW) { const int T = T_ % (8 * 12 * 256);
+        const int sub = T & 255, bgh = T >> 8, h = bgh & 3, g = (bgh >> 2) % 3, b = bgh / 12;
+        const int tpc = 256 >> (2 * g), r = sub / tpc, j = sub % tpc;
+        att::prompt_tile(rp, F.MIX, F.LSE, wl, b, g, h, r, j, lane_);
+      } }
+    if (mask & 2) for (int task = gw; task < 128 * 12 * 8 * REP_B; task += NGW) att::sample_task(F, rp, task % (128 * 12 * 8), lane_);
+    if (mask & 4) for (int it_ = gt; it_ < (M / 4) * 32 * REP_C; it_ += NGT) { const int it = it_ % ((M / 4) * 32);
+        const int ch = it & 31, row0 = (it >> 5) * 4; const bool smp = row0 >= MP;
+        const int t0 = smp ? ((row0 - MP) & 7) : (row0 & (TP - 1)), b = smp ? ((row0 - MP) >> 3) : (row0 >> 13);
+        v4u cw[6], hw[6], bw[4];
+#pragma unroll
+        for (int k = 0; k < 6; ++k) { const int row = row0 - 2 + k; if (k >= 2 || t0 > 0) { cw[k] = *(const v4u*)(F.PROJ + (size_t)row * NIN + 2560 + 8 * ch); hw[k] = *(const v4u*)(F.PROJ + (size_t)row * NIN + 2816 + 8 * ch); } else { cw[k] = (v4u){0u, 0u, 0u, 0u}; hw[k] = cw[k]; } }
+#pragma unroll
+        for (int k = 0; k < 4; ++k) bw[k] = *(const v4u*)(F.PROJ + (size_t)(row0 + k) * NIN + 2304 + 8 * ch);
+        float w0[8], w1[8], w2[8]; ld8f(F.conv_w + 8 * ch, w0); ld8f(F.conv_w + 256 + 8 * ch, w1); ld8f(F.conv_w + 512 + 8 * ch, w2);
+        float u[6][8];
+#pragma unroll
+        for (int k = 0; k < 6; ++k) { float cf[8], hf[8]; unpack8(cw[k], cf); unpack8(hw[k], hf);
+#pragma unroll
+            for (int e = 0; e < 8; ++e) u[k][e] = cf[e] * hf[e]; }
+        if (smp && t0 == 0) { ld8f(F.sconv + ((size_t)b * 2 + 0) * 256 + 8 * ch, u[0]); ld8f(F.sconv + ((size_t)b * 2 + 1) * 256 + 8 * ch, u[1]); }
+#pragma unroll
+        for (int k = 0; k < 4; ++k) { float bg[8], y[8]; unpack8(bw[k], bg);
+#pragma unroll
+            for (int e = 0; e < 8; ++e) y[e] = bg[e] * (w0[e] * u[k][e] + w1[e] * u[k + 1][e] + w2[e] * u[k + 2][e]);
+            v4u o; o.x = att::cvtpk(y[0], y[1]); o.y = att::cvtpk(y[2], y[3]); o.z = att::cvtpk(y[4], y[5]); o.w = att::cvtpk(y[6], y[7]);
+            *(v4u*)(F.MIX + (size_t)(row0 + k) * D + 768 + 8 * ch) = o; }
+    }
+    if (mask & 8) for (int g = 0; g < 3; ++g) {
         const int W = 128 << (2 * g); float* dst = F.out + (g == 0 ? O_KVP0 : (g == 1 ? O_KVP1 : O_KVP2));
-        for (int it = gt; it < 8 * W * 64; it += NGT) { const int ch = it & 31, sel = (it >> 5) & 1, br = it >> 6, rr = br % W, b = br / W;
-            float f[8]; unpack8(*(const v4u*)(F.PROJ + ((size_t)b * TP + TP - W + rr) * NIN + 768 + sel * 768 + g * 256 + 8 * ch), f);
-            float* o = dst + (size_t)it * 8; *(f32x4*)o = (f32x4){f[0], f[1], f[2], f[3]}; *(f32x4*)(o + 4) = (f32x4){f[4], f[5], f[6], f[7]}; }
+        { const int NK = 8 * W * 64;
+          for (int it0 = gt; it0 < NK; it0 += 4 * NGT) { v4u w[4];
+#pragma unroll
+            for (int k = 0; k < 4; ++k) { const int it = it0 + k * NGT; if (it < NK) { const int ch = it & 31, sel = (it >> 5) & 1, br = it >> 6, rr = br % W, b = br / W;
+                w[k] = *(const v4u*)(F.PROJ + ((size_t)b * TP + TP - W + rr) * NIN + 768 + sel * 768 + g * 256 + 8 * ch); } }
+#pragma unroll
+            for (int k = 0; k < 4; ++k) { const int it = it0 + k * NGT; if (it < NK) { float f[8]; unpack8(w[k], f);
+                float* o = dst + (size_t)it * 8; *(f32x4*)o = (f32x4){f[0], f[1], f[2], f[3]}; *(f32x4*)(o + 4) = (f32x4){f[4], f[5], f[6], f[7]}; } } } }
         float* dsts = F.out + (g == 0 ? O_KVS0 : (g == 1 ? O_KVS1 : O_KVS2));
         for (int it = gt; it < 128 * 8 * 64; it += NGT) { const int ch = it & 31, sel = (it >> 5) & 1, bt = it >> 6, t = bt & 7, b = bt >> 3;
             float f[8]; unpack8(*(const v4u*)(F.PROJ + ((size_t)MP + b * 8 + t) * NIN + 768 + sel * 768 + g * 256 + 8 * ch), f);
@@ -516,14 +558,21 @@
         float* o = F.out + O_CVS + (size_t)it * 8; *(f32x4*)o = (f32x4){u[0], u[1], u[2], u[3]}; *(f32x4*)(o + 4) = (f32x4){u[4], u[5], u[6], u[7]}; }
 }
 __device__ __forceinline__ void p2b_alpha(Frame& F) {
-    const int gt = F.vcu * (NWAVES * 64) + F.tid, NGT = F.G * NWAVES * 64;
-    for (int it = gt; it < M * 32; it += NGT) { const int row = it >> 5, h = (it >> 3) & 3, ch = it & 7;
-        const float l0 = F.LSE[(size_t)row * 12 + h], l1 = F.LSE[(size_t)row * 12 + 4 + h], l2 = F.LSE[(size_t)row * 12 + 8 + h];
-        const float mx = fmaxf(l0, fmaxf(l1, l2)); const float e0 = __builtin_amdgcn_exp2f(l0 - mx), e1 = __builtin_amdgcn_exp2f(l1 - mx), e2 = __builtin_amdgcn_exp2f(l2 - mx);
-        const float inv = 1.0f / (e0 + e1 + e2); const float al[3] = {e0 * inv, e1 * inv, e2 * inv};
-#pragma unroll
-        for (int g = 0; g < 3; ++g) { v4u* p = (v4u*)(F.MIX + (size_t)row * D + g * 256 + h * 64 + 8 * ch); float f[8]; unpack8(*p, f);
-            v4u o; o.x = pk2(f[0] * al[g], f[1] * al[g]); o.y = pk2(f[2] * al[g], f[3] * al[g]); o.z = pk2(f[4] * al[g], f[5] * al[g]); o.w = pk2(f[6] * al[g], f[7] * al[g]); *p = o; }
+    const int gt = F.vcu * (NWAVES * 64) + F.tid, NGT = F.G * NWAVES * 64; constexpr int NIT = M * 32;
+    for (int it0 = gt; it0 < NIT; it0 += 4 * NGT) {
+        float ls[4][3]; v4u mw[4][3];
+#pragma unroll
+        for (int k = 0; k < 4; ++k) { const int it = it0 + k * NGT; if (it < NIT) { const int row = it >> 5, h = (it >> 3) & 3, ch = it & 7;
+#pragma unroll
+            for (int g = 0; g < 3; ++g) { ls[k][g] = F.LSE[(size_t)row * 12 + 4 * g + h]; mw[k][g] = *(const v4u*)(F.MIX + (size_t)row * D + g * 256 + h * 64 + 8 * ch); } } }
+#pragma unroll
+        for (int k = 0; k < 4; ++k) { const int it = it0 + k * NGT; if (it < NIT) { const int row = it >> 5, h = (it >> 3) & 3, ch = it & 7;
+            const float mx = fmaxf(ls[k][0], fmaxf(ls[k][1], ls[k][2])); const float e0 = __builtin_amdgcn_exp2f(ls[k][0] - mx), e1 = __builtin_amdgcn_exp2f(ls[k][1] - mx), e2 = __builtin_amdgcn_exp2f(ls[k][2] - mx);
+            const float inv = 1.0f / (e0 + e1 + e2); const float al[3] = {e0 * inv, e1 * inv, e2 * inv};
+#pragma unroll
+            for (int g = 0; g < 3; ++g) { float f[8]; unpack8(mw[k][g], f);
+                v4u o; o.x = att::cvtpk(f[0] * al[g], f[1] * al[g]); o.y = att::cvtpk(f[2] * al[g], f[3] * al[g]); o.z = att::cvtpk(f[4] * al[g], f[5] * al[g]); o.w = att::cvtpk(f[6] * al[g], f[7] * al[g]);
+                *(v4u*)(F.MIX + (size_t)row * D + g * 256 + h * 64 + 8 * ch) = o; } } }
     }
 }
 __device__ __forceinline__ void p6_final(Frame& F) {
@@ -531,18 +580,23 @@
     f32x4 gf[4];
 #pragma unroll
     for (int j = 0; j < 4; ++j) gf[j] = ((const f32x4*)F.g_fin)[F.lane + 64 * j];
-    for (int m = gw; m < M; m += NGW) {
-        const float sp = F.lane < 16 ? F.ST2[(size_t)m * 16 + F.lane] : 0.f;
-        float ss = sp; ss += __shfl_xor(ss, 1); ss += __shfl_xor(ss, 2); ss += __shfl_xor(ss, 4); ss += __shfl_xor(ss, 8);
-        ss = __shfl(ss, 0);
-        const float rstd = __builtin_amdgcn_rsqf(ss * (1.0f / D) + EPS);
-        f32x4* xr = (f32x4*)(F.out + (size_t)m * D) + F.lane;
-#pragma unroll
-        for (int j = 0; j < 4; ++j) { const f32x4 v = xr[64 * j]; xr[64 * j] = v * rstd * gf[j]; }
-    }
-}
-
-struct Args { const float* in[14]; float* out; unsigned char* ws; int ph_lo, ph_hi; };
+    for (int m0 = gw * 4; m0 < M; m0 += NGW * 4) {
+        float sp[4]; f32x4 v[4][4];
+#pragma unroll
+        for (int r = 0; r < 4; ++r) sp[r] = F.ST2[(size_t)(m0 + r) * 16 + (F.lane & 15)];
+#pragma unroll
+        for (int r = 0; r < 4; ++r)
+#pragma unroll
+            for (int j = 0; j < 4; ++j) v[r][j] = ((const f32x4*)(F.out + (size_t)(m0 + r) * D))[F.lane + 64 * j];
+#pragma unroll
+        for (int r = 0; r < 4; ++r) { float ss = sp[r]; ss += __shfl_xor(ss, 1); ss += __shfl_xor(ss, 2); ss += __shfl_xor(ss, 4); ss += __shfl_xor(ss, 8);
+            const float rstd = __builtin_amdgcn_rsqf(ss * (1.0f / D) + EPS);
+#pragma unroll
+            for (int j = 0; j < 4; ++j) ((f32x4*)(F.out + (size_t)(m0 + r) * D))[F.lane + 64 * j] = v[r][j] * rstd * gf[j]; }
+    }
+}
+
+struct Args { const float* in[14]; float* out; unsigned char* ws; int ph_lo, ph_hi, probe, pad; };
 __global__ void __launch_bounds__(NWAVES * 64, 2) mega_fwd(Args args) {
     extern __shared__ __attribute__((aligned(16))) unsigned char lds[];
     cg::grid_group grid = cg::this_grid();
@@ -569,7 +623,7 @@
         if (PROBE_REP == 1) { __syncthreads(); pg8::gemm_phase<pg8::EpiScaleBf16<0>, pg8::StaticOrder, PG8_ALIGN, PG8_SP2>(F.lds, g, S, E); }
     }
     SEAM(1);
-    if (IN(2)) { p2_mixers(F); if (PROBE_REP == 2) { __syncthreads(); p2_mixers(F); } }
+    if (IN(2)) p2_mixers(F, 15);
     SEAM(2);
     if (IN(3)) p2b_alpha(F);
     SEAM(3);
@@ -609,7 +663,7 @@
     if (grid < 0) return;
     Args a{};
     for (int i = 0; i < 14; ++i) a.in[i] = (const float*)d_in[i];
-    a.out = (float*)d_out; a.ws = (unsigned char*)d_ws;
+    a.out = (float*)d_out; a.ws = (unsigned char*)d_ws; a.probe = PROBE_P2MASK;
     if (MK_N_LAUNCHES == 1) {
         a.ph_lo = 0; a.ph_hi = 8;
         void* kargs[] = {&a};
```

Result: no change. 2.576 ms (-0.1%).
